# Performance work log

Measured on AMD Instinct MI355X. Metric: run time of the kernel, lower is better.

The kernel has to match this reference:

```python
"""Hybrid diffusion backbone (parallel head groups) over latent tokens with an un-noised context prefix.

Each of DEPTH layers:
  adaLN-modulated RMSNorm -> one combined input projection whose columns are partitioned into
    A: 2-D neighbourhood attention heads (8 x 128; 8x16 clamped grid window plus all context keys
       in one softmax; learned per-head 2-D relative position bias)
    B: Fourier mixing channel groups (4 x 128; real part of the 2-D DFT over positions x group channels)
    C: Hyena order-2 channels (512; centred width-3 short conv gates, two-sided implicit long filters
       applied through rfft / irfft with zero padding to 2L)
  -> per-group RMSNorm, concatenation over groups, one output projection, adaLN gate, residual add;
  adaLN-modulated RMSNorm -> gated MLP with a centred depthwise conv before the activation -> gate, residual.
Context tokens share all layer weights, are modulated by c_ctx and read only context tokens.

Inputs:  x (BATCH, SEQ, D_MODEL), c (BATCH, D_MODEL), ctx (BATCH, CTX_LEN, D_MODEL), c_ctx (D_MODEL,),
         per-layer weights stacked on a leading DEPTH axis.
Output:  (BATCH, SEQ, D_MODEL) latent stream after the final RMSNorm.
"""
import math
import jax
import jax.numpy as jnp
from jax import lax
import numpy as np

D_MODEL = 2048
BATCH = 2
SEQ = 16384
DEPTH = 4

GRID_W = 64
CTX_LEN = 256
D_MIX = D_MODEL
HEAD_DIM = 128
NA_WIDTH = D_MIX // 2
NA_HEADS = NA_WIDTH // HEAD_DIM
NA_KH = 8
NA_KW = 16
FN_WIDTH = D_MIX // 4
FN_GROUPS = 4
FN_GROUP_DIM = FN_WIDTH // FN_GROUPS
HY_WIDTH = D_MIX - NA_WIDTH - FN_WIDTH
HY_ORDER = 2
HY_BANDS = 16
HY_EMB = 1 + 2 * HY_BANDS
HY_FILTER_HIDDEN = 64
HY_FAST_DECAY = 0.3
HY_SLOW_DECAY = 1.5
HY_TARGET = 1e-2
HY_MIN_DECAY = math.log(HY_TARGET) / HY_SLOW_DECAY
HY_MAX_DECAY = math.log(HY_TARGET) / HY_FAST_DECAY
CONV_W = 3
D_FF = 11 * D_MODEL // 4
D_IN = 3 * NA_WIDTH + FN_WIDTH + (HY_ORDER + 1) * HY_WIDTH
N_MOD = 6
EPS = 1e-6


def rmsnorm(x, g):
    xf = x.astype(jnp.float32)
    y = xf * lax.rsqrt(jnp.mean(xf * xf, axis=-1, keepdims=True) + EPS)
    return (y * g.astype(jnp.float32)).astype(x.dtype)


def modulate(h, shift, scale):
    return h * (1 + scale) + shift


def dwconv_centred(x, w, b):
    L = x.shape[1]
    pad = CONV_W // 2
    xp = jnp.pad(x, ((0, 0), (pad, pad), (0, 0)))
    return sum(xp[:, j:j + L] * w[j] for j in range(CONV_W)) + b


def heads(t):
    return t.reshape(*t.shape[:-1], NA_HEADS, HEAD_DIM)


def split_projection(p):
    o1, o2, o3 = NA_WIDTH, 2 * NA_WIDTH, 3 * NA_WIDTH
    o4 = o3 + FN_WIDTH
    return p[..., :o1], p[..., o1:o2], p[..., o2:o3], p[..., o3:o4], p[..., o4:]


def neighbourhood_attention(q, k, v, kc, vc, rpb):
    B, L, H, Dh = q.shape
    rows = L // GRID_W
    kh = min(NA_KH, rows)
    n_loc = kh * NA_KW
    scale = Dh ** -0.5
    col = np.arange(GRID_W)
    col_start = np.clip(col - NA_KW // 2, 0, GRID_W - NA_KW)
    col_idx = col_start[:, None] + np.arange(NA_KW)[None, :]
    dcol = col_idx - col[:, None] + (NA_KW - 1)
    rpb_cols = rpb[:, :, dcol]
    kg = k.reshape(B, rows, GRID_W, H, Dh)
    vg = v.reshape(B, rows, GRID_W, H, Dh)
    q_rows = q.reshape(B, rows, GRID_W, H, Dh).transpose(1, 0, 2, 3, 4)

    def row_block(args):
        r, q_r = args
        r0 = jnp.clip(r - kh // 2, 0, rows - kh)
        k_rows = lax.dynamic_slice_in_dim(kg, r0, kh, axis=1)
        v_rows = lax.dynamic_slice_in_dim(vg, r0, kh, axis=1)
        k_win = jnp.take(k_rows, col_idx, axis=2)
        v_win = jnp.take(v_rows, col_idx, axis=2)
        drow = r0 + jnp.arange(kh) - r + (NA_KH - 1)
        bias = jnp.take(rpb_cols, drow, axis=1).transpose(0, 2, 1, 3)
        s_loc = jnp.einsum("bqhd,biqjhd->bhqij", q_r, k_win).astype(jnp.float32) * scale
        s_loc = s_loc + bias.astype(jnp.float32)
        s_ctx = jnp.einsum("bqhd,bchd->bhqc", q_r, kc).astype(jnp.float32) * scale
        s = jnp.concatenate([s_loc.reshape(B, H, GRID_W, n_loc), s_ctx], axis=-1)
        p = jax.nn.softmax(s, axis=-1).astype(v.dtype)
        p_loc = p[..., :n_loc].reshape(B, H, GRID_W, kh, NA_KW)
        return (jnp.einsum("bhqij,biqjhd->bqhd", p_loc, v_win)
                + jnp.einsum("bhqc,bchd->bqhd", p[..., n_loc:], vc))

    out = lax.map(row_block, (jnp.arange(rows), q_rows))
    return out.transpose(1, 0, 2, 3, 4).reshape(B, L, H * Dh)


def context_attention(qc, kc, vc):
    B, Lc, H, Dh = qc.shape
    s = jnp.einsum("bqhd,bkhd->bhqk", qc, kc).astype(jnp.float32) * (Dh ** -0.5)
    p = jax.nn.softmax(s, axis=-1).astype(vc.dtype)
    return jnp.einsum("bhqk,bkhd->bqhd", p, vc).reshape(B, Lc, H * Dh)


def fourier_mix(f):
    B, L, _ = f.shape
    fg = f.astype(jnp.float32).reshape(B, L, FN_GROUPS, FN_GROUP_DIM)
    y = jnp.fft.fft2(fg, axes=(1, 3), norm="ortho").real
    return y.reshape(B, L, FN_WIDTH).astype(f.dtype)


def hyena_kernel_spectrum(L, w1, b1, w2, b2, w3, freq):
    pos = jnp.arange(L, dtype=jnp.float32)[:, None]
    t = pos / max(L - 1, 1)
    bands = jnp.linspace(1e-4, HY_BANDS - 1, HY_BANDS, dtype=jnp.float32)
    ang = bands * (2.0 * math.pi / L) * pos
    z = jnp.concatenate([t, jnp.cos(ang), -jnp.sin(ang)], axis=-1)
    hdn = jnp.sin(freq * (z @ w1 + b1))
    hdn = jnp.sin(freq * (hdn @ w2 + b2))
    h = (hdn @ w3).astype(jnp.float32).reshape(L, HY_ORDER, 2, HY_WIDTH)
    deltas = jnp.linspace(HY_MIN_DECAY, HY_MAX_DECAY, HY_WIDTH, dtype=jnp.float32)
    h = h * jnp.exp(-t * jnp.abs(deltas))[:, None, None, :]
    hf, hb = h[:, :, 0], h[:, :, 1]
    kernel = jnp.concatenate([hf, jnp.zeros_like(hf[:1]), hb[:0:-1]], axis=0)
    return jnp.fft.rfft(kernel, axis=0)


def long_conv(z, k_spec, bias):
    L = z.shape[1]
    zf = z.astype(jnp.float32)
    y = jnp.fft.irfft(jnp.fft.rfft(zf, n=2 * L, axis=1) * k_spec, n=2 * L, axis=1)[:, :L]
    return (y + zf * bias).astype(z.dtype)


def hyena_mix(u, conv_w, conv_b, k_spec, bias):
    u = dwconv_centred(u, conv_w, conv_b)
    v, x1, x2 = jnp.split(u, HY_ORDER + 1, axis=-1)
    z = x1 * long_conv(v, k_spec[:, 0], bias[0])
    return x2 * long_conv(z, k_spec[:, 1], bias[1])


def merge_groups(a, f, hy, g):
    o1, o2 = NA_WIDTH, NA_WIDTH + FN_WIDTH
    return jnp.concatenate([rmsnorm(a, g[:o1]), rmsnorm(f, g[o1:o2]), rmsnorm(hy, g[o2:])], axis=-1)


def conv_gated_mlp(h, w_up, conv_w, conv_b, w_down):
    gate, up = jnp.split(h @ w_up, 2, axis=-1)
    return (jax.nn.gelu(dwconv_centred(gate, conv_w, conv_b), approximate=True) * up) @ w_down


def setup_inputs(seed: int = 0) -> dict:
    key = jax.random.key(seed)
    ks = jax.random.split(key, 26)

    def nrm(k, shape, s):
        return s * jax.random.normal(k, shape, dtype=jnp.float32)

    def gain(k, shape):
        return 1.0 + 0.02 * jax.random.normal(k, shape, dtype=jnp.float32)

    return {
        "x": nrm(ks[0], (BATCH, SEQ, D_MODEL), 1.0),
        "c": nrm(ks[1], (BATCH, D_MODEL), 1.0),
        "ctx": nrm(ks[2], (BATCH, CTX_LEN, D_MODEL), 1.0),
        "c_ctx": nrm(ks[3], (D_MODEL,), 1.0),
        "ada_w": nrm(ks[4], (DEPTH, D_MODEL, N_MOD * D_MODEL), 0.3 * D_MODEL ** -0.5),
        "ada_b": nrm(ks[5], (DEPTH, N_MOD * D_MODEL), 0.02),
        "norm1_g": gain(ks[6], (DEPTH, D_MODEL)),
        "norm2_g": gain(ks[7], (DEPTH, D_MODEL)),
        "w_in": nrm(ks[8], (DEPTH, D_MODEL, D_IN), D_MODEL ** -0.5),
        "na_rpb": nrm(ks[9], (DEPTH, NA_HEADS, 2 * NA_KH - 1, 2 * NA_KW - 1), 0.02),
        "hy_conv_w": nrm(ks[10], (DEPTH, CONV_W, (HY_ORDER + 1) * HY_WIDTH), CONV_W ** -0.5),
        "hy_conv_b": nrm(ks[11], (DEPTH, (HY_ORDER + 1) * HY_WIDTH), 0.02),
        "hy_w1": nrm(ks[12], (DEPTH, HY_EMB, HY_FILTER_HIDDEN), HY_EMB ** -0.5),
        "hy_b1": nrm(ks[13], (DEPTH, HY_FILTER_HIDDEN), 0.02),
        "hy_w2": nrm(ks[14], (DEPTH, HY_FILTER_HIDDEN, HY_FILTER_HIDDEN), HY_FILTER_HIDDEN ** -0.5),
        "hy_b2": nrm(ks[15], (DEPTH, HY_FILTER_HIDDEN), 0.02),
        "hy_w3": nrm(ks[16], (DEPTH, HY_FILTER_HIDDEN, HY_ORDER * 2 * HY_WIDTH), HY_FILTER_HIDDEN ** -0.5),
        "hy_freq": gain(ks[17], (DEPTH, HY_FILTER_HIDDEN)),
        "hy_bias": nrm(ks[18], (DEPTH, HY_ORDER, HY_WIDTH), 0.1),
        "mix_norm_g": gain(ks[19], (DEPTH, D_MIX)),
        "w_out": nrm(ks[20], (DEPTH, D_MIX, D_MODEL), D_MIX ** -0.5),
        "ffn_w_up": nrm(ks[21], (DEPTH, D_MODEL, 2 * D_FF), D_MODEL ** -0.5),
        "ffn_conv_w": nrm(ks[22], (DEPTH, CONV_W, D_FF), CONV_W ** -0.5),
        "ffn_conv_b": nrm(ks[23], (DEPTH, D_FF), 0.02),
        "ffn_w_down": nrm(ks[24], (DEPTH, D_FF, D_MODEL), D_FF ** -0.5),
        "final_norm_g": gain(ks[25], (D_MODEL,)),
    }


def reference(x, c, ctx, c_ctx, ada_w, ada_b, norm1_g, norm2_g, w_in, na_rpb,
              hy_conv_w, hy_conv_b, hy_w1, hy_b1, hy_w2, hy_b2, hy_w3, hy_freq, hy_bias,
              mix_norm_g, w_out, ffn_w_up, ffn_conv_w, ffn_conv_b, ffn_w_down, final_norm_g):
    L = x.shape[1]
    Lc = ctx.shape[1]
    xc = ctx
    s_lat = jax.nn.silu(c)
    s_ctx = jax.nn.silu(c_ctx)
    for l in range(DEPTH):
        update_ctx = l < DEPTH - 1
        mod = (s_lat @ ada_w[l] + ada_b[l])[:, None, :]
        sh1, sc1, g1, sh2, sc2, g2 = jnp.split(mod, N_MOD, axis=-1)
        mod_c = s_ctx @ ada_w[l] + ada_b[l]
        csh1, csc1, cg1, csh2, csc2, cg2 = jnp.split(mod_c, N_MOD, axis=-1)
        filt = (hy_w1[l], hy_b1[l], hy_w2[l], hy_b2[l], hy_w3[l], hy_freq[l])

        h = modulate(rmsnorm(x, norm1_g[l]), sh1, sc1)
        hc = modulate(rmsnorm(xc, norm1_g[l]), csh1, csc1)
        q, k, v, f, hy = split_projection(h @ w_in[l])
        if update_ctx:
            qc, kc, vc, fc, hyc = split_projection(hc @ w_in[l])
        else:
            kc, vc = jnp.split(hc @ w_in[l][:, NA_WIDTH:3 * NA_WIDTH], 2, axis=-1)
        kc_h, vc_h = heads(kc), heads(vc)
        a = neighbourhood_attention(heads(q), heads(k), heads(v), kc_h, vc_h, na_rpb[l])
        y = merge_groups(a, fourier_mix(f),
                         hyena_mix(hy, hy_conv_w[l], hy_conv_b[l], hyena_kernel_spectrum(L, *filt), hy_bias[l]),
                         mix_norm_g[l])
        x = x + g1 * (y @ w_out[l])
        if update_ctx:
            ac = context_attention(heads(qc), kc_h, vc_h)
            yc = merge_groups(ac, fourier_mix(fc),
                              hyena_mix(hyc, hy_conv_w[l], hy_conv_b[l], hyena_kernel_spectrum(Lc, *filt), hy_bias[l]),
                              mix_norm_g[l])
            xc = xc + cg1 * (yc @ w_out[l])

        ffn = (ffn_w_up[l], ffn_conv_w[l], ffn_conv_b[l], ffn_w_down[l])
        x = x + g2 * conv_gated_mlp(modulate(rmsnorm(x, norm2_g[l]), sh2, sc2), *ffn)
        if update_ctx:
            xc = xc + cg2 * conv_gated_mlp(modulate(rmsnorm(xc, norm2_g[l]), csh2, csc2), *ffn)
    return rmsnorm(x, final_norm_g)
```

## Files before the change

kernel.hip:

```cpp
#include <hip/hip_runtime.h>
#include <cstdio>
#include <cstdint>
namespace pg8 {
#define PG8_LAS __attribute__((address_space(3)))
typedef unsigned short bf16_t;
typedef short bf16x8 __attribute__((ext_vector_type(8)));
typedef float f32x4 __attribute__((ext_vector_type(4)));
typedef unsigned u32x4 __attribute__((ext_vector_type(4)));
constexpr int BM = 256, BK = 64, HALF = 128, HTB = HALF * BK * 2  , STAGE_BYTES = 8 * HTB, NXCD = 8, WGM = 8;

__host__ __device__ __forceinline__ int lds_byte(int r, int c) { const int st = (r >> 4) * 2 + (c >> 5), rr = r & 15, cc = c & 31, ob = rr * 64 + cc * 2; return st * 1024 + (ob ^ (((ob >> 9) & 1) << 5)); }
__host__ __device__ __forceinline__ void stage_rc(int b, int& R, int& C) { const int st = b / 1024, sb = b % 1024, swz = sb ^ (((sb >> 9) & 1) << 5); R = (st >> 1) * 16 + swz / 64; C = (st & 1) * 32 + (swz % 64) / 2; }
__host__ __device__ __forceinline__ int perm32(int rho) { const int n = rho >> 4, i = rho & 15; return 8 * (i >> 2) + 4 * n + (i & 3); }

struct Unit { int pm, pn, type; };

__device__ __forceinline__ void map_unit(int w, int nwg, int nM, int nN, Unit& u) {
    { const int q = nwg / NXCD, r = nwg % NXCD, xcd = w % NXCD, off = w / NXCD; w = (xcd < r ? xcd * (q + 1) : r * (q + 1) + (xcd - r) * q) + off; }
    const int nig = WGM * nN, gid = w / nig, fm = gid * WGM, gsz = (nM - fm) < WGM ? (nM - fm) : WGM;
    u.pm = fm + ((w % nig) % gsz); u.pn = (w % nig) / gsz;
}
struct Sched2 {
    int n1, nM1, nN1, n2, nM2, nN2, G, c; const char *A1, *B1, *A2, *B2; size_t tstep;
    __device__ __forceinline__ bool next(int i, Unit& u) const {
        const long L = (long)i * G + c;
        if (L < n1) { map_unit((int)L, n1, nM1, nN1, u); u.type = 0; return true; }
        if (L < n1 + n2) { map_unit((int)L - n1, n2, nM2, nN2, u); u.type = 1; return true; }
        return false;
    }
    __device__ __forceinline__ const char* a_ptr(const Unit& u) const { return (u.type ? A2 : A1) + (size_t)u.pm * tstep; }
    __device__ __forceinline__ const char* b_ptr(const Unit& u) const { return (u.type ? B2 : B1) + (size_t)u.pn * tstep; }
    __device__ __forceinline__ void a_ready(const Unit&) const {}
    __device__ __forceinline__ void done(const Unit&) const {}
};

struct SchedK {
    int nsub, nN, ksplit, pm0, G, c; const char *A, *B; size_t tstep, kbytes;
    __device__ __forceinline__ bool next(int i, Unit& u) const {
        const long L = (long)i * G + c; if (L >= nsub) return false;
        const int j = (int)L / ksplit; u.type = (int)L % ksplit; u.pm = pm0 + j / nN; u.pn = j % nN; return true;
    }
    __device__ __forceinline__ const char* a_ptr(const Unit& u) const { return A + (size_t)u.pm * tstep + (size_t)u.type * kbytes; }
    __device__ __forceinline__ const char* b_ptr(const Unit& u) const { return B + (size_t)u.pn * tstep + (size_t)u.type * kbytes; }
    __device__ __forceinline__ void a_ready(const Unit&) const {}
    __device__ __forceinline__ void done(const Unit&) const {}
};

__device__ __forceinline__ unsigned cvt_pk_bf16(float lo, float hi) { unsigned r; asm volatile("v_cvt_pk_bf16_f32 %0, %1, %2" : "=v"(r) : "v"(lo), "v"(hi)); return r; }
typedef float f32x2 __attribute__((ext_vector_type(2)));

template <class Epi, class Sched, bool ALIGN_EPI = false, bool SP2 = false>
__device__ __forceinline__ void gemm_phase(PG8_LAS unsigned char* lds, const int Kdim  , const int Klen  , const Sched& S, const Epi& E) {
    int tid_ = threadIdx.x; asm volatile("" : "+v"(tid_));
    const int tid = tid_, wid = __builtin_amdgcn_readfirstlane(tid >> 6), lane = tid & 63, wr = wid >> 2, wc = wid & 3, fr = lane & 15, fq = lane >> 4;
    const int K = Kdim, nt = Klen / BK;
    unsigned voffA[2], voffB[2];
#pragma unroll
    for (int i = 0; i < 2; ++i) { int R, C; stage_rc(tid * 16 + i * 8192, R, C); const int Rb = Epi::PERM ? ((R & ~31) + perm32(R & 31)) : R;
        voffA[i] = (unsigned)(R * K + C) * 2u; voffB[i] = (unsigned)(Rb * K + C) * 2u; }
    const size_t kstep = (size_t)(BK * 2);
    const size_t hstep = (size_t)HALF * K * 2;
    const size_t tstep = 2 * hstep;
    const unsigned ldsw = (unsigned)wid * 1024u;
    const int aoff = lds_byte(wr * 64 + fr, fq * 8), boff = lds_byte(wc * 32 + fr, fq * 8);
#define PG8_SA(b, h) (((b) * 2 + (h)) * HTB)
#define PG8_SB(b, h) ((4 + (b) * 2 + (h)) * HTB)
#define PG8_STAGE(bufoff, gbase, voff) do { _Pragma("unroll") for (int _i = 0; _i < 2; ++_i) \
        __builtin_amdgcn_global_load_lds((const unsigned*)((const char*)(gbase) + (voff)[_i]), (PG8_LAS unsigned*)(lds + (bufoff) + ldsw + _i * 8192), 16, 0, 0); } while (0)
#define PG8_LDA(dst, b, h) do { _Pragma("unroll") for (int m = 0; m < 4; ++m) _Pragma("unroll") for (int k = 0; k < 2; ++k) dst[m][k] = *(const PG8_LAS bf16x8*)(lds + PG8_SA(b, h) + aoff + m * 2048 + k * 1024); } while (0)
#define PG8_LDB(dst, b, h) do { _Pragma("unroll") for (int n = 0; n < 2; ++n) _Pragma("unroll") for (int k = 0; k < 2; ++k) dst[n][k] = *(const PG8_LAS bf16x8*)(lds + PG8_SB(b, h) + boff + n * 2048 + k * 1024); } while (0)
#define PG8_MMA(ai, bj, At, Bt) do { __builtin_amdgcn_s_setprio(1); _Pragma("unroll") for (int m = 0; m < 4; ++m) _Pragma("unroll") for (int n = 0; n < 2; ++n) _Pragma("unroll") for (int k = 0; k < 2; ++k) \
        acc[ai][bj][m][n] = __builtin_amdgcn_mfma_f32_16x16x32_bf16(Bt[n][k], At[m][k], acc[ai][bj][m][n], 0, 0, 0); __builtin_amdgcn_s_setprio(0); } while (0)
#define PG8_WAIT_V(n) asm volatile("s_waitcnt vmcnt(" #n ")" ::: "memory")
#define PG8_WAIT_L(n) asm volatile("s_waitcnt lgkmcnt(" #n ")" ::: "memory")
#define PG8_BAR __builtin_amdgcn_s_barrier()
#define PG8_SCHED __builtin_amdgcn_sched_barrier(0)
    Unit cur, nxt; int ui = 0;
    if (!S.next(0, cur)) return;
    f32x4 acc[2][2][4][2];
#pragma unroll
    for (int a = 0; a < 2; ++a)
#pragma unroll
        for (int b = 0; b < 2; ++b)
#pragma unroll
            for (int m = 0; m < 4; ++m)
#pragma unroll
                for (int n = 0; n < 2; ++n) acc[a][b][m][n] = (f32x4){0.f, 0.f, 0.f, 0.f};
    bf16x8 At[4][2], B0[2][2], B1[2][2];
    const char* cA = S.a_ptr(cur); const char* cB = S.b_ptr(cur);
    S.a_ready(cur);
    if constexpr (SP2) {
        PG8_STAGE(PG8_SB(0, 0), cB, voffB); PG8_STAGE(PG8_SB(0, 1), cB + hstep, voffB); PG8_STAGE(PG8_SA(0, 0), cA, voffA); PG8_STAGE(PG8_SA(0, 1), cA + hstep, voffA);
        if (wr == 1) PG8_BAR;
        PG8_WAIT_V(2); PG8_BAR;
        PG8_STAGE(PG8_SB(1, 0), cB + kstep, voffB); PG8_STAGE(PG8_SA(1, 0), cA + kstep, voffA); PG8_STAGE(PG8_SB(1, 1), cB + hstep + kstep, voffB);
        PG8_WAIT_V(6); PG8_BAR;
    } else {
        PG8_STAGE(PG8_SB(0, 0), cB, voffB); PG8_STAGE(PG8_SA(0, 0), cA, voffA); PG8_STAGE(PG8_SB(0, 1), cB + hstep, voffB); PG8_STAGE(PG8_SA(0, 1), cA + hstep, voffA);
        if (wr == 1) PG8_BAR;
        PG8_WAIT_V(4); PG8_BAR;
        PG8_STAGE(PG8_SB(1, 0), cB + kstep, voffB); PG8_STAGE(PG8_SA(1, 0), cA + kstep, voffA); PG8_STAGE(PG8_SB(1, 1), cB + hstep + kstep, voffB);
        PG8_WAIT_V(6); PG8_BAR;
    }
    for (;;) {
        const bool has_next = S.next(ui + 1, nxt);
        const char* nA = has_next ? S.a_ptr(nxt) : cA; const char* nB = has_next ? S.b_ptr(nxt) : cB;
        for (int t = 0; t < nt; t += 2) {
            const bool last = (t == nt - 2);
            const char* a1 = cA + (size_t)(t + 1) * kstep;
            const char* a2 = last ? nA : cA + (size_t)(t + 2) * kstep; const char* b2 = last ? nB : cB + (size_t)(t + 2) * kstep;
            const char* a3 = a2 + kstep; const char* b3 = b2 + kstep;
            if (last && has_next) S.a_ready(nxt);
            if constexpr (SP2) {
            PG8_LDB(B0, 0, 0); PG8_LDB(B1, 0, 1); PG8_SCHED; PG8_LDA(At, 0, 0); PG8_STAGE(PG8_SA(1, 1), a1 + hstep, voffA);
            PG8_WAIT_V(8); PG8_WAIT_L(0); PG8_BAR; PG8_MMA(0, 0, At, B0); PG8_MMA(0, 1, At, B1); PG8_BAR; PG8_SCHED;
            PG8_LDA(At, 0, 1); PG8_STAGE(PG8_SB(0, 0), b2, voffB); PG8_STAGE(PG8_SB(0, 1), b2 + hstep, voffB); PG8_STAGE(PG8_SA(0, 0), a2, voffA);
            PG8_WAIT_V(8); PG8_WAIT_L(0); PG8_BAR; PG8_MMA(1, 0, At, B0); PG8_MMA(1, 1, At, B1); PG8_BAR; PG8_SCHED;
            PG8_LDB(B0, 1, 0); PG8_LDB(B1, 1, 1); PG8_SCHED; PG8_LDA(At, 1, 0); PG8_STAGE(PG8_SA(0, 1), a2 + hstep, voffA);
            PG8_WAIT_V(8); PG8_WAIT_L(0); PG8_BAR; PG8_MMA(0, 0, At, B0); PG8_MMA(0, 1, At, B1); PG8_BAR; PG8_SCHED;
            PG8_LDA(At, 1, 1); PG8_STAGE(PG8_SB(1, 0), b3, voffB); PG8_STAGE(PG8_SB(1, 1), b3 + hstep, voffB); PG8_STAGE(PG8_SA(1, 0), a3, voffA);
            PG8_WAIT_V(8); PG8_WAIT_L(0); PG8_BAR; PG8_MMA(1, 0, At, B0); PG8_MMA(1, 1, At, B1); PG8_BAR; PG8_SCHED;
            } else {
            PG8_LDB(B0, 0, 0); PG8_SCHED; PG8_LDA(At, 0, 0); PG8_STAGE(PG8_SA(1, 1), a1 + hstep, voffA);
            PG8_WAIT_L(8); PG8_BAR; PG8_WAIT_L(0); PG8_MMA(0, 0, At, B0); PG8_BAR; PG8_SCHED;
            PG8_LDB(B1, 0, 1); PG8_STAGE(PG8_SB(0, 0), b2, voffB);
            PG8_BAR; PG8_WAIT_L(0); PG8_MMA(0, 1, At, B1); PG8_BAR;
            PG8_LDA(At, 0, 1); PG8_STAGE(PG8_SA(0, 0), a2, voffA);
            PG8_BAR; PG8_WAIT_L(0); PG8_MMA(1, 0, At, B0); PG8_BAR; PG8_SCHED;
            PG8_STAGE(PG8_SB(0, 1), b2 + hstep, voffB);
            PG8_WAIT_V(6); PG8_BAR; PG8_MMA(1, 1, At, B1); PG8_BAR;
            PG8_LDB(B0, 1, 0); PG8_SCHED; PG8_LDA(At, 1, 0); PG8_STAGE(PG8_SA(0, 1), a2 + hstep, voffA);
            PG8_WAIT_L(8); PG8_BAR; PG8_WAIT_L(0); PG8_MMA(0, 0, At, B0); PG8_BAR; PG8_SCHED;
            PG8_LDB(B1, 1, 1); PG8_STAGE(PG8_SB(1, 0), b3, voffB);
            PG8_BAR; PG8_WAIT_L(0); PG8_MMA(0, 1, At, B1); PG8_BAR;
            PG8_LDA(At, 1, 1); PG8_STAGE(PG8_SA(1, 0), a3, voffA);
            PG8_BAR; PG8_WAIT_L(0); PG8_MMA(1, 0, At, B0); PG8_BAR; PG8_SCHED;
            PG8_STAGE(PG8_SB(1, 1), b3 + hstep, voffB);
            PG8_WAIT_V(6); PG8_BAR; PG8_MMA(1, 1, At, B1); PG8_BAR;
            }
        }
        if constexpr (ALIGN_EPI) { if (wr == 0) PG8_BAR; }
        if constexpr (!Epi::AFTER_DRAIN) { E(acc, cur, wr, wc, fr, fq); S.done(cur); }
        if (!has_next) break;
#pragma unroll
        for (int a = 0; a < 2; ++a)
#pragma unroll
            for (int b = 0; b < 2; ++b)
#pragma unroll
                for (int m = 0; m < 4; ++m)
#pragma unroll
                    for (int n = 0; n < 2; ++n) acc[a][b][m][n] = (f32x4){0.f, 0.f, 0.f, 0.f};
        cur = nxt; cA = nA; cB = nB; ++ui;
        if constexpr (ALIGN_EPI) { if (wr == 1) PG8_BAR; }
    }
    PG8_WAIT_V(0);
    if constexpr (!ALIGN_EPI) { if (wr == 0) PG8_BAR; }
    PG8_BAR;
    if constexpr (Epi::AFTER_DRAIN) { E.fused(acc, cur, wr, wc, fr, fq, lds, wid, lane); S.done(cur); }
#undef PG8_SA
#undef PG8_SB
#undef PG8_STAGE
#undef PG8_LDA
#undef PG8_LDB
#undef PG8_MMA
#undef PG8_WAIT_V
#undef PG8_WAIT_L
#undef PG8_BAR
#undef PG8_SCHED
}
}

constexpr int NWAVES = 8, NTHR = 512;
constexpr int DM = 2048, BATCH = 2, SEQ = 16384, DEPTH = 4, GRIDW = 64, GROWS = 256, CTXL = 256;
constexpr int NAW = 1024, NHEAD = 8, HDIM = 128, FNW = 512, HYW = 512, DFF = 5632, DIN = 5120, NMOD = 6;
constexpr int ML = BATCH * SEQ, MC = BATCH * CTXL, MT = ML + MC;
constexpr int PML = ML / 256, PMT = MT / 256;
constexpr int NEDGE = MT / 64 * 2;
constexpr float EPS = 1e-6f;
constexpr float LOG2E = 1.4426950408889634f;
constexpr float QSCALE = 0.08838834764831845f * LOG2E;
constexpr float HY_MIN_DECAY = -3.0701134573253945f, HY_MAX_DECAY = -15.350567286626973f;

constexpr size_t MiB = 1u << 20;
constexpr size_t WS_CTL = 0, CTL_ZERO_BYTES = 1 * MiB;
constexpr size_t WS_MOD = 1 * MiB;
constexpr size_t WS_XC = 2 * MiB;
constexpr size_t WS_HFC = 6 * MiB;
constexpr size_t WS_HF = 8 * MiB;
constexpr size_t WS_WIN = WS_HF + 128 * MiB;
constexpr size_t WS_WOUT = WS_WIN + 80 * MiB;
constexpr size_t WS_WUP = WS_WOUT + 32 * MiB;
constexpr size_t WS_WDN = WS_WUP + 176 * MiB;
constexpr size_t WS_H = WS_WDN + 88 * MiB;
constexpr size_t WS_QK = WS_H + 130 * MiB;
constexpr size_t WS_VT = WS_QK + 130 * MiB;
constexpr size_t WS_T32 = WS_VT + 65 * MiB;
constexpr size_t WS_A = WS_T32 + 260 * MiB;
constexpr size_t WS_HID = WS_QK;
constexpr size_t WS_EDGE = WS_A + 65 * MiB;
constexpr size_t EDGE_ELEMS = (size_t)NEDGE * DFF;
constexpr size_t WS_KS = WS_EDGE + 68 * MiB;
constexpr size_t WS_SLAB = WS_KS + 64 * MiB;
constexpr size_t WS_END = WS_SLAB + 16 * MiB;
static_assert((size_t)MT * DFF * 2 <= WS_EDGE - WS_QK, "hidden overlay");
static_assert(3 * EDGE_ELEMS * 4 <= 68 * MiB, "edge buffers");
static_assert((size_t)MT * DM * 2 == 130 * MiB && (size_t)1024 * MT * 2 == 65 * MiB && (size_t)2048 * MT * 4 == 260 * MiB, "sizes");
constexpr int CW_BAR = 4096;

constexpr int RING_BYTES = 131072;
constexpr int XTRA_OFF = RING_BYTES, XTRA_BYTES = 28672;
constexpr int MISC_OFF = XTRA_OFF + XTRA_BYTES;
constexpr int TW_OFF = XTRA_OFF + 24576;
constexpr int ATT_KC_OFF = 0, ATT_KC_PITCH = 272, ATT_VC_OFF = 256 * ATT_KC_PITCH, ATT_VC_PITCH = 528, ATT_BIAS_OFF = ATT_VC_OFF + 128 * ATT_VC_PITCH;
static_assert(ATT_BIAS_OFF + 8 * 465 * 4 <= TW_OFF, "attention LDS map");
constexpr int LDS_BYTES = MISC_OFF + 256;

#define GAS __attribute__((address_space(1)))
#define LAS __attribute__((address_space(3)))
typedef unsigned short bf16;
typedef unsigned v4u __attribute__((ext_vector_type(4)));
typedef unsigned v2u __attribute__((ext_vector_type(2)));
typedef float f32x4 __attribute__((ext_vector_type(4)));
typedef float f32x2 __attribute__((ext_vector_type(2)));
typedef short bf16x8 __attribute__((ext_vector_type(8)));
#define LDS_WAIT() asm volatile("s_waitcnt lgkmcnt(0)" ::: "memory")
__device__ __forceinline__ unsigned f2bf(float f) { unsigned u = __builtin_bit_cast(unsigned, f); return (u + 0x7fffu + ((u >> 16) & 1u)) >> 16; }
__device__ __forceinline__ unsigned pk2(float lo, float hi) { return f2bf(lo) | (f2bf(hi) << 16); }
__device__ __forceinline__ float bf2f(unsigned short b) { return __builtin_bit_cast(float, (unsigned)b << 16); }
__device__ __forceinline__ f32x2 cmul(f32x2 a, f32x2 b) { return (f32x2){a.x * b.x - a.y * b.y, a.x * b.y + a.y * b.x}; }
__device__ __forceinline__ f32x2 cconj(f32x2 a) { return (f32x2){a.x, -a.y}; }
__device__ __forceinline__ float lane_read(float v, int src_lane) { return __builtin_bit_cast(float, __builtin_amdgcn_ds_bpermute(src_lane << 2, __builtin_bit_cast(int, v))); }
template <int CTRL> __device__ __forceinline__ float dpp_ror(float v) { return __builtin_bit_cast(float, __builtin_amdgcn_update_dpp(0, __builtin_bit_cast(int, v), CTRL, 0xf, 0xf, false)); }
__device__ __forceinline__ float wave_sum(float v, int lane) {
#pragma unroll
    for (int o = 1; o < 64; o <<= 1) v += lane_read(v, lane ^ o);
    return v;
}
__device__ __forceinline__ float gelu_tanh(float x) {
    const float t = x * (1.0f + 0.044715f * x * x) * (-2.302208198f);
    const float e = __builtin_amdgcn_exp2f(t);
    return x * __builtin_amdgcn_rcpf(1.0f + e);
}
#define XB_LAS_DEFINED
#define XB_TMO      128
#define XB_XCNT(j)  (256  + 64 * (j))
#define XB_XSUB(j)  (1280 + 64 * (j))
#define XB_XGEN(j)  (2304 + 64 * (j))
#define XB_TOP      3328
#define XB_TOPGEN   3392
#define XCD_BAR_WORDS 3456
#define XB_SPIN_CAP (1u << 18)

__device__ __forceinline__ unsigned xb_ld(unsigned* p)              { return __hip_atomic_load(p, __ATOMIC_RELAXED, __HIP_MEMORY_SCOPE_AGENT); }
__device__ __forceinline__ unsigned xb_add(unsigned* p, unsigned v) { return __hip_atomic_fetch_add(p, v, __ATOMIC_RELAXED, __HIP_MEMORY_SCOPE_AGENT); }
__device__ __forceinline__ unsigned xb_xcc_id() { return (unsigned)__builtin_amdgcn_s_getreg((3 << 11) | 20) & 0xFu; }
#define XB_SPIN(cond, bar) do { unsigned _sp = 0; while (cond) { __builtin_amdgcn_s_sleep(1); \
    if ((++_sp & 255u) == 0u) { if (xb_ld(&(bar)[XB_TMO])) break; if (_sp > XB_SPIN_CAP) { atomicAdd(&(bar)[XB_TMO], 1u); break; } } } } while (0)

struct XcdBarrier {
    unsigned* bar; unsigned x;
    volatile LAS unsigned* st;
};

__device__ __forceinline__ XcdBarrier xcd_barrier_post(unsigned* bar, volatile LAS unsigned* st) {
    XcdBarrier b; b.bar = bar; b.x = xb_xcc_id(); b.st = st;
    if (threadIdx.x == 0) (void)xb_add(&bar[XB_XCNT(b.x)], 1u);
    return b;
}
__device__ __forceinline__ void xcd_barrier_complete(unsigned* bar, unsigned x, unsigned& nloc, unsigned& nx) {
    const unsigned G = gridDim.x * gridDim.y * gridDim.z;
    unsigned sum, cnt, mine, sp = 0u;
    for (;;) {
        sum = 0u; cnt = 0u; mine = 0u;
#pragma unroll
        for (unsigned j = 0; j < 16; ++j) { const unsigned c = xb_ld(&bar[XB_XCNT(j)]); sum += c; cnt += (c > 0u) ? 1u : 0u; mine = (j == x) ? c : mine; }
        if (sum == G) break;
        __builtin_amdgcn_s_sleep(1);
        if ((++sp & 255u) == 0u) { if (xb_ld(&bar[XB_TMO])) break; if (sp > XB_SPIN_CAP) { atomicAdd(&bar[XB_TMO], 1u); break; } }
    }
    nloc = mine > 0u ? mine : 1u; nx = cnt > 0u ? cnt : 1u;
}

__device__ __forceinline__ void xcd_barrier(const XcdBarrier& b) {
    asm volatile("s_waitcnt vmcnt(0)" ::: "memory");
    __syncthreads();
    if (threadIdx.x == 0) {
        unsigned* bar = b.bar;
        __builtin_amdgcn_s_waitcnt(0);
        unsigned nloc = b.st[0], nx = b.st[1];
        if (nloc == 0u) { xcd_barrier_complete(bar, b.x, nloc, nx); b.st[0] = nloc; b.st[1] = nx; }
        const unsigned old = xb_add(&bar[XB_XSUB(b.x)], 1u);
        const unsigned gen = old / nloc;
        if (old + 1u == (gen + 1u) * nloc) {
            __builtin_amdgcn_fence(__ATOMIC_RELEASE, "agent");
            asm volatile("s_waitcnt vmcnt(0)" ::: "memory");
            const unsigned og = xb_add(&bar[XB_TOP], 1u);
            const unsigned tg = og / nx;
            if (og + 1u == (tg + 1u) * nx) xb_add(&bar[XB_TOPGEN], 1u);
            else XB_SPIN(xb_ld(&bar[XB_TOPGEN]) == tg, bar);
            __builtin_amdgcn_fence(__ATOMIC_ACQUIRE, "agent");
            xb_add(&bar[XB_XGEN(b.x)], 1u);
            asm volatile("s_waitcnt vmcnt(0)" ::: "memory");
        } else {
            XB_SPIN(xb_ld(&bar[XB_XGEN(b.x)]) == gen, bar);
            __builtin_amdgcn_fence(__ATOMIC_ACQUIRE, "agent");
            asm volatile("s_waitcnt vmcnt(0)" ::: "memory");
        }
    }
    __syncthreads();
}


struct Args { const GAS float* in[26]; GAS float* out; GAS unsigned char* ws; };
struct Frame {
    LAS unsigned char* lds;
    int tid, lane, wave;
    int vcu, G;
    GAS unsigned char* ws;
    GAS float* out;
};
typedef const float* cfptr_t;
__device__ __forceinline__ const GAS float* in_ptr(int k) { asm volatile("" : "+s"(k));
    const __attribute__((address_space(4))) cfptr_t* kp = (const __attribute__((address_space(4))) cfptr_t*)__builtin_amdgcn_kernarg_segment_ptr(); return (const GAS float*)kp[k]; }
enum { I_x, I_c, I_ctx, I_c_ctx, I_ada_w, I_ada_b, I_norm1_g, I_norm2_g, I_w_in, I_na_rpb, I_hy_conv_w, I_hy_conv_b, I_hy_w1, I_hy_b1, I_hy_w2, I_hy_b2, I_hy_w3, I_hy_freq, I_hy_bias,
       I_mix_norm_g, I_w_out, I_ffn_w_up, I_ffn_conv_w, I_ffn_conv_b, I_ffn_w_down, I_final_norm_g };
#define IN(name) in_ptr(I_##name)
#define WSP(T, off) ((GAS T*)(F.ws + (off)))

__device__ __forceinline__ void pa_adaln(Frame& F) {
    LAS float* sv = (LAS float*)F.lds;
    LAS float* red = (LAS float*)(F.lds + 3 * DM * 4);
    const GAS float* p_c = IN(c); const GAS float* p_cc = IN(c_ctx); const GAS float* p_aw = IN(ada_w); const GAS float* p_ab = IN(ada_b);
    for (int i = F.tid; i < 3 * DM; i += NTHR) { const int s = i / DM, k = i % DM; const float v = s < 2 ? p_c[s * DM + k] : p_cc[k]; sv[i] = v / (1.0f + __expf(-v)); }
    __syncthreads();
    GAS float* MOD = WSP(float, WS_MOD);
    const int cg = F.tid & 63, ks = F.tid >> 6;
    for (int item = F.vcu; item < DEPTH * 48; item += F.G) {
        const int l = item / 48, j0 = (item % 48) * 256;
        const GAS float* wp = p_aw + ((size_t)l * DM + ks * 256) * (NMOD * DM) + j0 + 4 * cg;
        f32x4 a0 = {0.f, 0.f, 0.f, 0.f}, a1 = a0, a2 = a0;
#pragma unroll 8
        for (int kk = 0; kk < 256; ++kk) {
            const f32x4 w = *(const GAS f32x4*)(wp + (size_t)kk * (NMOD * DM));
            const float s0 = sv[ks * 256 + kk], s1 = sv[DM + ks * 256 + kk], s2 = sv[2 * DM + ks * 256 + kk];
            a0 += w * s0; a1 += w * s1; a2 += w * s2;
        }
        *(LAS f32x4*)(red + (ks * 3 + 0) * 256 + 4 * cg) = a0; *(LAS f32x4*)(red + (ks * 3 + 1) * 256 + 4 * cg) = a1; *(LAS f32x4*)(red + (ks * 3 + 2) * 256 + 4 * cg) = a2;
        __syncthreads();
        if (F.tid < 192) {
            const int s = F.tid >> 6, cc = F.tid & 63;
            f32x4 t = *(const GAS f32x4*)(p_ab + (size_t)l * (NMOD * DM) + j0 + 4 * cc);
#pragma unroll
            for (int q = 0; q < 8; ++q) t += *(LAS f32x4*)(red + (q * 3 + s) * 256 + 4 * cc);
            *(GAS f32x4*)(MOD + ((size_t)l * 3 + s) * (NMOD * DM) + j0 + 4 * cc) = t;
        }
        __syncthreads();
    }
}
__device__ __forceinline__ void transpose_item(const GAS float* W, int K, int N, GAS bf16* WT, int k0, int n0, int drow0, LAS float* scr, int lane) {
#pragma unroll 8
    for (int i = 0; i < 32; ++i) { const int kk = 2 * i + (lane >> 5); scr[kk * 33 + (lane & 31)] = W[(size_t)(k0 + kk) * N + n0 + (lane & 31)]; }
    LDS_WAIT(); asm volatile("" ::: "memory");
    const int c = lane & 7;
#pragma unroll
    for (int j = 0; j < 4; ++j) { const int n = (lane >> 3) + 8 * j; const LAS float* s = scr + (8 * c) * 33 + n;
        v4u o; o.x = pk2(s[0 * 33], s[1 * 33]); o.y = pk2(s[2 * 33], s[3 * 33]); o.z = pk2(s[4 * 33], s[5 * 33]); o.w = pk2(s[6 * 33], s[7 * 33]);
        *(GAS v4u*)(WT + (size_t)(drow0 + n) * K + k0 + 8 * c) = o; }
    LDS_WAIT(); asm volatile("" ::: "memory");
}
__device__ __forceinline__ void pa_ctx_copy(Frame& F) {
    const GAS f32x4* src = (const GAS f32x4*)IN(ctx); GAS f32x4* dst = WSP(f32x4, WS_XC);
    for (int i = F.vcu * NTHR + F.tid; i < MC * DM / 4; i += F.G * NTHR) dst[i] = src[i];
}
__device__ __forceinline__ void pa_weights(Frame& F) {
    const GAS float* p_win = IN(w_in); const GAS float* p_wout = IN(w_out); const GAS float* p_wup = IN(ffn_w_up); const GAS float* p_wdn = IN(ffn_w_down);
    {
        LAS float* wt = (LAS float*)F.lds;
        LAS float* tab = (LAS float*)(F.lds + 64 * 129 * 4);
        if (F.tid < 128) tab[F.tid] = cospif((float)F.tid * (1.0f / 64.0f));
        for (int item = F.vcu; item < DEPTH * 4 * 32; item += F.G) {
            const int l = item >> 7, g = (item >> 5) & 3, k0 = (item & 31) * 64;
            __syncthreads();
            for (int i = F.tid; i < 64 * 128; i += NTHR) { const int kk = i >> 7, cc = i & 127; wt[kk * 129 + cc] = p_win[((size_t)l * DM + k0 + kk) * DIN + 3072 + g * 128 + cc]; }
            __syncthreads();
            const int kk = F.tid & 63;
            GAS bf16* dst = WSP(bf16, WS_WIN) + ((size_t)l * DIN + 3072 + g * 128) * DM + k0 + kk;
            for (int i = 0; i < 16; ++i) {
                const int mp = (F.tid >> 6) + 8 * i;
                const int mm = mp <= 64 ? mp : mp - 64, sh = mp <= 64 ? 0 : 96;
                float a = 0.f;
                const int add = mp <= 64 ? 0 : 32; (void)sh;
#pragma unroll 8
                for (int cc = 0; cc < 128; ++cc) a += wt[kk * 129 + cc] * tab[(mm * cc + add) & 127];
                dst[(size_t)mp * DM] = (bf16)f2bf(a);
            }
        }
        __syncthreads();
    }
    LAS float* scr = (LAS float*)(F.lds + F.wave * 16384);
    const int gw = F.vcu * NWAVES + F.wave, NGW = F.G * NWAVES;
    constexpr int I_IN = 32 * 144, I_OUT = 32 * 64, I_UP = 32 * 352, I_DN = 88 * 64, I_L = I_IN + I_OUT + I_UP + I_DN;
    for (int it = gw; it < DEPTH * I_L; it += NGW) {
        const int l = it / I_L; int r = it % I_L;
        if (r < I_IN) { const int kb = r / 144; int nb = r % 144; if (nb >= 96) nb += 16;
            transpose_item(p_win + (size_t)l * DM * DIN, DM, DIN, WSP(bf16, WS_WIN) + (size_t)l * DIN * DM, kb * 64, nb * 32, nb * 32, scr, F.lane); continue; }
        r -= I_IN;
        if (r < I_OUT) { const int kb = r / 64, nb = r % 64;
            transpose_item(p_wout + (size_t)l * DM * DM, DM, DM, WSP(bf16, WS_WOUT) + (size_t)l * DM * DM, kb * 64, nb * 32, nb * 32, scr, F.lane); continue; }
        r -= I_OUT;
        if (r < I_UP) { const int kb = r / 352, nb = r % 352; const int n0 = nb * 32;
            const int drow = n0 < DFF ? (n0 >> 7) * 256 + (n0 & 127) : ((n0 - DFF) >> 7) * 256 + 128 + ((n0 - DFF) & 127);
            transpose_item(p_wup + (size_t)l * DM * 2 * DFF, DM, 2 * DFF, WSP(bf16, WS_WUP) + (size_t)l * 2 * DFF * DM, kb * 64, n0, drow, scr, F.lane); continue; }
        r -= I_UP;
        { const int kb = r / 64, nb = r % 64;
            transpose_item(p_wdn + (size_t)l * DFF * DM, DFF, DM, WSP(bf16, WS_WDN) + (size_t)l * DM * DFF, kb * 64, nb * 32, nb * 32, scr, F.lane); }
    }
}

__device__ __forceinline__ void norm_phase(Frame& F, int l, int which, bool with_ctx, int nslab) {
    const GAS float* gain = (which ? IN(norm2_g) : IN(norm1_g)) + (size_t)l * DM;
    const GAS float* MOD = WSP(float, WS_MOD) + (size_t)l * 3 * (NMOD * DM);
    const bool first = (l == 0 && which == 0);
    const GAS float* xl = first ? IN(x) : F.out; const GAS float* xc = first ? IN(ctx) : WSP(float, WS_XC);
    GAS bf16* H = WSP(bf16, WS_H);
    const int gw = F.vcu * NWAVES + F.wave, NGW = F.G * NWAVES, nrows = with_ctx ? MT : ML;
    for (int row = gw; row < nrows; row += NGW) {
        const int s = row < SEQ ? 0 : row < ML ? 1 : 2;
        const GAS float* xr = row < ML ? xl + (size_t)row * DM : xc + (size_t)(row - ML) * DM;
        const GAS float* shp = MOD + (size_t)s * (NMOD * DM) + (which ? 3 : 0) * DM; const GAS float* scp = shp + DM;
        f32x4 v[8]; float ss = 0.f;
#pragma unroll
        for (int j = 0; j < 8; ++j) v[j] = *(const GAS f32x4*)(xr + 4 * (F.lane + 64 * j));
        if (row >= ML && nslab > 0) {
            const GAS float* sl = WSP(float, WS_SLAB) + (size_t)(row - ML) * DM; GAS float* xw = WSP(float, WS_XC) + (size_t)(row - ML) * DM;
            for (int ks = 0; ks < nslab; ++ks)
#pragma unroll
                for (int j = 0; j < 8; ++j) v[j] += *(const GAS f32x4*)(sl + (size_t)ks * MC * DM + 4 * (F.lane + 64 * j));
#pragma unroll
            for (int j = 0; j < 8; ++j) *(GAS f32x4*)(xw + 4 * (F.lane + 64 * j)) = v[j];
        }
#pragma unroll
        for (int j = 0; j < 8; ++j) ss += (v[j].x * v[j].x + v[j].y * v[j].y) + (v[j].z * v[j].z + v[j].w * v[j].w);
        const float rstd = 1.0f / sqrtf(wave_sum(ss, F.lane) * (1.0f / DM) + EPS);
        GAS bf16* hr = H + (size_t)row * DM;
#pragma unroll
        for (int j = 0; j < 8; ++j) { const int k = 4 * (F.lane + 64 * j);
            const f32x4 g = *(const GAS f32x4*)(gain + k), sc = *(const GAS f32x4*)(scp + k), sh = *(const GAS f32x4*)(shp + k);
            const f32x4 y = (v[j] * rstd * g) * (1.0f + sc) + sh;
            v2u o; o.x = pk2(y.x, y.y); o.y = pk2(y.z, y.w); *(GAS v2u*)(hr + k) = o; }
    }
}
__device__ __forceinline__ void final_norm_phase(Frame& F) {
    const GAS float* p_g = IN(final_norm_g);
    const int gw = F.vcu * NWAVES + F.wave, NGW = F.G * NWAVES;
    for (int row = gw; row < ML; row += NGW) {
        GAS float* xr = F.out + (size_t)row * DM;
        f32x4 v[8]; float ss = 0.f;
#pragma unroll
        for (int j = 0; j < 8; ++j) { v[j] = *(const GAS f32x4*)(xr + 4 * (F.lane + 64 * j)); ss += (v[j].x * v[j].x + v[j].y * v[j].y) + (v[j].z * v[j].z + v[j].w * v[j].w); }
        const float rstd = 1.0f / sqrtf(wave_sum(ss, F.lane) * (1.0f / DM) + EPS);
#pragma unroll
        for (int j = 0; j < 8; ++j) { const int k = 4 * (F.lane + 64 * j); *(GAS f32x4*)(xr + k) = v[j] * rstd * *(const GAS f32x4*)(p_g + k); }
    }
}

__device__ __forceinline__ void filter_phase(Frame& F, int l, bool with_ctx) {
    LAS float* h1 = (LAS float*)F.lds;
    LAS float* h2 = (LAS float*)(F.lds + 64 * 65 * 4);
    const GAS float* w1 = IN(hy_w1) + (size_t)l * 33 * 64; const GAS float* b1 = IN(hy_b1) + (size_t)l * 64;
    const GAS float* w2 = IN(hy_w2) + (size_t)l * 64 * 64; const GAS float* b2 = IN(hy_b2) + (size_t)l * 64;
    const GAS float* w3 = IN(hy_w3) + (size_t)l * 64 * 2048; const GAS float* fq = IN(hy_freq) + (size_t)l * 64;
    const int nitems = with_ctx ? 288 : 256;
    for (int item = F.vcu; item < nitems; item += F.G) {
        const bool isc = item >= 256; const int Lq = isc ? CTXL : SEQ; const int n0 = (isc ? (item - 256) >> 3 : item) * 64;
        const int ck_lo = isc ? (item & 7) : 0, ck_hi = isc ? ck_lo + 1 : 8;
        const int p = F.tid & 63, jg = F.wave;
        const float pos = (float)(n0 + p), t = pos / (float)(Lq - 1);
        __syncthreads();
        {
            float zf[33]; zf[0] = t;
#pragma unroll
            for (int i = 0; i < 16; ++i) { const float band = 1e-4f + (float)i * ((15.0f - 1e-4f) / 15.0f); const float ang = band * (6.283185307179586f / (float)Lq) * pos; zf[1 + i] = cosf(ang); zf[17 + i] = -sinf(ang); }
#pragma unroll 1
            for (int jj = 0; jj < 8; ++jj) { const int j = jg * 8 + jj; float a = b1[j];
#pragma unroll
                for (int i = 0; i < 33; ++i) a += zf[i] * w1[i * 64 + j];
                h1[p * 65 + j] = sinf(fq[j] * a); }
        }
        __syncthreads();
#pragma unroll 1
        for (int jj = 0; jj < 8; ++jj) { const int j = jg * 8 + jj; float a = b2[j];
#pragma unroll 8
            for (int i = 0; i < 64; ++i) a += h1[p * 65 + i] * w2[i * 64 + j];
            h2[p * 65 + j] = sinf(fq[j] * a); }
        __syncthreads();
        GAS float* dst = isc ? WSP(float, WS_HFC) : WSP(float, WS_HF);
        LAS float* w3s = (LAS float*)(F.lds + 2 * 64 * 65 * 4);
        for (int ck = ck_lo; ck < ck_hi; ++ck) {
            __syncthreads();
#pragma unroll 4
            for (int i = F.tid; i < 64 * 64; i += NTHR) { const int jr = i >> 6, c4 = (i & 63) * 4; *(LAS f32x4*)(w3s + jr * 256 + c4) = *(const GAS f32x4*)(w3 + (size_t)jr * 2048 + ck * 256 + c4); }
            __syncthreads();
            f32x4 a[8];
#pragma unroll
            for (int q = 0; q < 8; ++q) a[q] = (f32x4){0.f, 0.f, 0.f, 0.f};
#pragma unroll 2
            for (int i = 0; i < 64; ++i) { const float hvi = h2[p * 65 + i]; const LAS f32x4* wr = (const LAS f32x4*)(w3s + i * 256 + jg * 32);
#pragma unroll
                for (int q = 0; q < 8; ++q) a[q] += wr[q] * hvi; }
#pragma unroll
            for (int q = 0; q < 8; ++q)
#pragma unroll
                for (int e = 0; e < 4; ++e) { const int col = ck * 256 + jg * 32 + q * 4 + e, ch = col & 511;
                    const float delta = fabsf(HY_MIN_DECAY + (HY_MAX_DECAY - HY_MIN_DECAY) * ((float)ch / 511.0f));
                    const float val = a[q][e] * __expf(-t * delta); const int n = n0 + p;
                    if (col & 512) dst[(size_t)col * Lq + ((Lq - n) & (Lq - 1))] = n == 0 ? 0.f : val;
                    else dst[(size_t)col * Lq + n] = val; }
        }
    }
}

struct EpiIn {
    static constexpr bool PERM = true, AFTER_DRAIN = false;
    GAS bf16* QK; GAS bf16* VT; GAS float* T32;
    __device__ __forceinline__ void operator()(pg8::f32x4 (&acc)[2][2][4][2], const pg8::Unit& u, int wr_, int wc_, int fr_, int fq_) const {
        int t_ = threadIdx.x; asm volatile("" : "+v"(t_));
        const int fr = t_ & 15, fq = (t_ >> 4) & 3, wc = (t_ >> 6) & 3, wr = t_ >> 8; (void)wr_; (void)wc_; (void)fr_; (void)fq_;
        const int row0 = u.pm * 256 + wr * 64 + fr, col0 = u.pn * 256 + wc * 32 + 8 * fq;
        if (u.type == 0) {
            const float sc = u.pn < 4 ? QSCALE : 1.0f;
#pragma unroll
            for (int ai = 0; ai < 2; ++ai)
#pragma unroll
                for (int m = 0; m < 4; ++m) { GAS bf16* rowp = QK + (size_t)(row0 + ai * 128 + m * 16) * 2048 + col0;
#pragma unroll
                    for (int bj = 0; bj < 2; ++bj) { const pg8::f32x4 v0 = acc[ai][bj][m][0] * sc, v1 = acc[ai][bj][m][1] * sc;
                        v4u w; w.x = pg8::cvt_pk_bf16(v0[0], v0[1]); w.y = pg8::cvt_pk_bf16(v0[2], v0[3]); w.z = pg8::cvt_pk_bf16(v1[0], v1[1]); w.w = pg8::cvt_pk_bf16(v1[2], v1[3]);
                        *(GAS v4u*)(rowp + bj * 128) = w; } }
        } else if (u.pm < 4) {
#pragma unroll
            for (int ai = 0; ai < 2; ++ai)
#pragma unroll
                for (int m = 0; m < 4; ++m) { GAS bf16* rowp = VT + (size_t)(row0 + ai * 128 + m * 16) * MT + col0;
#pragma unroll
                    for (int bj = 0; bj < 2; ++bj) { const pg8::f32x4 v0 = acc[ai][bj][m][0], v1 = acc[ai][bj][m][1];
                        v4u w; w.x = pg8::cvt_pk_bf16(v0[0], v0[1]); w.y = pg8::cvt_pk_bf16(v0[2], v0[3]); w.z = pg8::cvt_pk_bf16(v1[0], v1[1]); w.w = pg8::cvt_pk_bf16(v1[2], v1[3]);
                        *(GAS v4u*)(rowp + bj * 128) = w; } }
        } else {
#pragma unroll
            for (int ai = 0; ai < 2; ++ai)
#pragma unroll
                for (int m = 0; m < 4; ++m) { GAS float* rowp = T32 + (size_t)(row0 - 1024 + ai * 128 + m * 16) * MT + col0;
#pragma unroll
                    for (int bj = 0; bj < 2; ++bj) { *(GAS pg8::f32x4*)(rowp + bj * 128) = acc[ai][bj][m][0]; *(GAS pg8::f32x4*)(rowp + bj * 128 + 4) = acc[ai][bj][m][1]; } }
        }
    }
};
struct EpiRes {
    static constexpr bool PERM = false, AFTER_DRAIN = false;
    const GAS float* base_l; const GAS float* base_c; GAS float* out_l; GAS float* out_c; const GAS float* gate;
    __device__ __forceinline__ void operator()(pg8::f32x4 (&acc)[2][2][4][2], const pg8::Unit& u, int wr_, int wc_, int fr_, int fq_) const {
        int t_ = threadIdx.x; asm volatile("" : "+v"(t_));
        const int fr = t_ & 15, fq = (t_ >> 4) & 3, wc = (t_ >> 6) & 3, wr = t_ >> 8; (void)wr_; (void)wc_; (void)fr_; (void)fq_;
        const int row0 = u.pm * 256 + wr * 64 + fr, col0 = u.pn * 256 + wc * 32 + 4 * fq;
        const int s = u.pm < PML / 2 ? 0 : u.pm < PML ? 1 : 2;
        const GAS float* bs = u.pm < PML ? base_l + (size_t)row0 * DM : base_c + (size_t)(row0 - ML) * DM;
        GAS float* os = u.pm < PML ? out_l + (size_t)row0 * DM : out_c + (size_t)(row0 - ML) * DM;
        pg8::f32x4 gv[2][2];
#pragma unroll
        for (int bj = 0; bj < 2; ++bj)
#pragma unroll
            for (int n = 0; n < 2; ++n) gv[bj][n] = *(const GAS pg8::f32x4*)(gate + (size_t)s * (NMOD * DM) + col0 + bj * 128 + n * 16);
#pragma unroll
        for (int ai = 0; ai < 2; ++ai)
#pragma unroll
            for (int m = 0; m < 4; ++m) { const size_t off = (size_t)(ai * 128 + m * 16) * DM + col0;
#pragma unroll
                for (int bj = 0; bj < 2; ++bj)
#pragma unroll
                    for (int n = 0; n < 2; ++n) { const pg8::f32x4 b = *(const GAS pg8::f32x4*)(bs + off + bj * 128 + n * 16);
                        *(GAS pg8::f32x4*)(os + off + bj * 128 + n * 16) = b + gv[bj][n] * acc[ai][bj][m][n]; }
                asm volatile("" ::: "memory"); }
    }
};
struct EpiSlab {
    static constexpr bool PERM = false, AFTER_DRAIN = false;
    GAS float* slab; const GAS float* gate;
    __device__ __forceinline__ void operator()(pg8::f32x4 (&acc)[2][2][4][2], const pg8::Unit& u, int wr_, int wc_, int fr_, int fq_) const {
        int t_ = threadIdx.x; asm volatile("" : "+v"(t_));
        const int fr = t_ & 15, fq = (t_ >> 4) & 3, wc = (t_ >> 6) & 3, wr = t_ >> 8; (void)wr_; (void)wc_; (void)fr_; (void)fq_;
        const int row0 = u.pm * 256 + wr * 64 + fr - ML, col0 = u.pn * 256 + wc * 32 + 4 * fq;
        pg8::f32x4 gv[2][2];
#pragma unroll
        for (int bj = 0; bj < 2; ++bj)
#pragma unroll
            for (int n = 0; n < 2; ++n) gv[bj][n] = *(const GAS pg8::f32x4*)(gate + (size_t)2 * (NMOD * DM) + col0 + bj * 128 + n * 16);
        GAS float* sb = slab + (size_t)u.type * MC * DM;
#pragma unroll
        for (int ai = 0; ai < 2; ++ai)
#pragma unroll
            for (int m = 0; m < 4; ++m) { GAS float* os = sb + (size_t)(row0 + ai * 128 + m * 16) * DM + col0;
#pragma unroll
                for (int bj = 0; bj < 2; ++bj)
#pragma unroll
                    for (int n = 0; n < 2; ++n) *(GAS pg8::f32x4*)(os + bj * 128 + n * 16) = gv[bj][n] * acc[ai][bj][m][n]; }
    }
};
struct EpiUp {
    static constexpr bool PERM = true, AFTER_DRAIN = false;
    GAS bf16* HID; GAS float* EG; GAS float* EP; GAS float* EU; const GAS float* cw; const GAS float* cb;
    __device__ __forceinline__ void operator()(pg8::f32x4 (&acc)[2][2][4][2], const pg8::Unit& u, int wr_, int wc_, int fr_, int fq_) const {
        int t_ = threadIdx.x; asm volatile("" : "+v"(t_));
        const int fr = t_ & 15, fq = (t_ >> 4) & 3, wc = (t_ >> 6) & 3, wr = t_ >> 8; (void)wr_; (void)wc_; (void)fr_; (void)fq_;
        const unsigned hc0 = (unsigned)(u.pn * 128 + wc * 32 + 8 * fq);
        const bool e0 = fr == 0, e3 = fr == 15;
        __builtin_amdgcn_sched_barrier(0);
#pragma unroll
        for (int ai = 0; ai < 2; ++ai) {
            const int rbase = u.pm * 256 + ai * 128 + wr * 64;
            const unsigned eb0 = (unsigned)((rbase >> 6) << 1) * (unsigned)DFF, eb3 = eb0 + (unsigned)DFF;
#pragma unroll
            for (int n = 0; n < 2; ++n) {
                const unsigned hc = hc0 + 4u * (unsigned)n;
                const pg8::f32x4 w0 = *(const GAS pg8::f32x4*)&cw[hc], w1 = *(const GAS pg8::f32x4*)&cw[(unsigned)DFF + hc], w2 = *(const GAS pg8::f32x4*)&cw[2u * (unsigned)DFF + hc], bb = *(const GAS pg8::f32x4*)&cb[hc];
                if (e0) { *(GAS pg8::f32x4*)&EG[eb0 + hc] = acc[ai][0][0][n]; *(GAS pg8::f32x4*)&EU[eb0 + hc] = acc[ai][1][0][n]; }
                if (e3) { *(GAS pg8::f32x4*)&EG[eb3 + hc] = acc[ai][0][3][n]; *(GAS pg8::f32x4*)&EU[eb3 + hc] = acc[ai][1][3][n]; }
#pragma unroll
                for (int j = 0; j < 4; ++j) {
                    float pr[4], nx[4], gg[4];
#pragma unroll
                    for (int m = 0; m < 4; ++m) { gg[m] = acc[ai][0][m][n][j]; pr[m] = dpp_ror<0x121>(gg[m]); nx[m] = dpp_ror<0x12F>(gg[m]); }
#pragma unroll
                    for (int m = 0; m < 4; ++m) {
                        const float pv = fr > 0 ? pr[m] : (m > 0 ? pr[m > 0 ? m - 1 : 0] : 0.f);
                        const float nv = fr < 15 ? nx[m] : (m < 3 ? nx[m < 3 ? m + 1 : 3] : 0.f);
                        const float cv = w0[j] * pv + w1[j] * gg[m] + w2[j] * nv + bb[j];
                        if (m == 0) { if (e0) EP[eb0 + hc + (unsigned)j] = cv; } if (m == 3) { if (e3) EP[eb3 + hc + (unsigned)j] = cv; }
                        acc[ai][0][m][n][j] = gelu_tanh(cv) * acc[ai][1][m][n][j];
                    }
                }
                asm volatile("" ::: "memory"); __builtin_amdgcn_sched_barrier(0);
            }
#pragma unroll
            for (int m = 0; m < 4; ++m) {
                if (!((m == 0 && e0) || (m == 3 && e3))) {
                    const pg8::f32x4 v0 = acc[ai][0][m][0], v1 = acc[ai][0][m][1];
                    v4u w; w.x = pg8::cvt_pk_bf16(v0[0], v0[1]); w.y = pg8::cvt_pk_bf16(v0[2], v0[3]); w.z = pg8::cvt_pk_bf16(v1[0], v1[1]); w.w = pg8::cvt_pk_bf16(v1[2], v1[3]);
                    *(GAS v4u*)&HID[(unsigned)(rbase + m * 16 + fr) * (unsigned)DFF + hc0] = w;
                }
            }
        }
    }
};
__device__ __forceinline__ void edge_fix_phase(Frame& F, int l, bool with_ctx) {
    const GAS float* EG = WSP(float, WS_EDGE); const GAS float* EP = EG + EDGE_ELEMS; const GAS float* EU = EP + EDGE_ELEMS;
    const GAS float* cw = IN(ffn_conv_w) + (size_t)l * 3 * DFF;
    GAS bf16* HID = WSP(bf16, WS_HID);
    const int ne = with_ctx ? NEDGE : ML / 64 * 2, total = ne * (DFF / 4);
    for (int i = F.vcu * NTHR + F.tid; i < total; i += F.G * NTHR) {
        const int e = i / (DFF / 4), c = (i % (DFF / 4)) * 4;
        const int r = (e >> 1) * 64 + (e & 1) * 63;
        f32x4 p = *(const GAS f32x4*)(EP + (size_t)e * DFF + c);
        if (e & 1) { const int nr = r + 1; if (nr != SEQ && nr != ML && nr != ML + CTXL && nr != MT) p += *(const GAS f32x4*)(cw + 2 * DFF + c) * *(const GAS f32x4*)(EG + (size_t)(e + 1) * DFF + c); }
        else { if (r != 0 && r != SEQ && r != ML && r != ML + CTXL) p += *(const GAS f32x4*)(cw + c) * *(const GAS f32x4*)(EG + (size_t)(e - 1) * DFF + c); }
        const f32x4 up = *(const GAS f32x4*)(EU + (size_t)e * DFF + c);
        v2u o; o.x = pk2(gelu_tanh(p.x) * up.x, gelu_tanh(p.y) * up.y); o.y = pk2(gelu_tanh(p.z) * up.z, gelu_tanh(p.w) * up.w);
        *(GAS v2u*)(HID + (size_t)r * DFF + c) = o;
    }
}

#define MFMA16(a, b, c) __builtin_amdgcn_mfma_f32_16x16x32_bf16((a), (b), (c), 0, 0, 0)
struct AttnK { bf16x8 kf[2][4]; };
struct AttnV { bf16x8 vf[8]; };
__device__ __forceinline__ void attn_load_k(AttnK& C, const GAS bf16* kbase  , int q, int g) {
#pragma unroll
    for (int T = 0; T < 2; ++T) { const unsigned koff = (unsigned)((8 * (q >> 2) + 4 * T + (q & 3)) * 2048 + 8 * g);
#pragma unroll
        for (int dc = 0; dc < 4; ++dc) C.kf[T][dc] = *(const GAS bf16x8*)(kbase + koff + 32 * dc); }
}
__device__ __forceinline__ void attn_load_v(AttnV& C, const GAS bf16* vbase  , int q, int g) {
    const unsigned voff = (unsigned)(q * MT + 8 * g);
#pragma unroll
    for (int dt = 0; dt < 8; ++dt) { const GAS bf16* vrow = vbase + (size_t)dt * 16 * MT; C.vf[dt] = *(const GAS bf16x8*)(vrow + voff); }
}
__device__ __forceinline__ void attn_load_k_ctx(AttnK& C, const LAS unsigned char* KC, int cc, int q, int g) {
#pragma unroll
    for (int T = 0; T < 2; ++T) { const int kk = 8 * (q >> 2) + 4 * T + (q & 3);
#pragma unroll
        for (int dc = 0; dc < 4; ++dc) C.kf[T][dc] = *(const LAS bf16x8*)(KC + (32 * cc + kk) * ATT_KC_PITCH + (32 * dc + 8 * g) * 2); }
}
__device__ __forceinline__ void attn_load_v_ctx(AttnV& C, const LAS unsigned char* VC, int cc, int q, int g) {
#pragma unroll
    for (int dt = 0; dt < 8; ++dt) C.vf[dt] = *(const LAS bf16x8*)(VC + (16 * dt + q) * ATT_VC_PITCH + (32 * cc + 8 * g) * 2);
}
__device__ __forceinline__ void attn_compute(const AttnK& C, const AttnV& V, const bf16x8 (&qf)[4], f32x4 (&o)[8], float& mrun, float& lsum, int lane, int g,
                                             bool masked, int keycol0, int cs, const LAS float* brow  , int cq) {
    f32x4 s[2];
#pragma unroll
    for (int T = 0; T < 2; ++T) { s[T] = (f32x4){0.f, 0.f, 0.f, 0.f};
#pragma unroll
        for (int dc = 0; dc < 4; ++dc) s[T] = MFMA16(C.kf[T][dc], qf[dc], s[T]); }
    if (masked) {
#pragma unroll
        for (int T = 0; T < 2; ++T)
#pragma unroll
            for (int i = 0; i < 4; ++i) { const int keycol = keycol0 + 8 * g + 4 * T + i; const bool ok = keycol >= cs && keycol < cs + 16;
                const int dcol = keycol - cq + 15; const float bv = brow[ok ? dcol : 0];
                s[T][i] = ok ? s[T][i] + bv : -1e30f; }
    }
    float cm = fmaxf(fmaxf(fmaxf(s[0][0], s[0][1]), fmaxf(s[0][2], s[0][3])), fmaxf(fmaxf(s[1][0], s[1][1]), fmaxf(s[1][2], s[1][3])));
    cm = fmaxf(cm, lane_read(cm, lane ^ 16)); cm = fmaxf(cm, lane_read(cm, lane ^ 32));
    const float mnew = fmaxf(mrun, cm), alpha = __builtin_amdgcn_exp2f(mrun - mnew);
    mrun = mnew;
    float p[8]; float ps = 0.f;
#pragma unroll
    for (int T = 0; T < 2; ++T)
#pragma unroll
        for (int i = 0; i < 4; ++i) { p[4 * T + i] = __builtin_amdgcn_exp2f(s[T][i] - mnew); ps += p[4 * T + i]; }
    lsum = lsum * alpha + ps;
    v4u pw; pw.x = pg8::cvt_pk_bf16(p[0], p[1]); pw.y = pg8::cvt_pk_bf16(p[2], p[3]); pw.z = pg8::cvt_pk_bf16(p[4], p[5]); pw.w = pg8::cvt_pk_bf16(p[6], p[7]);
    const bf16x8 pf = __builtin_bit_cast(bf16x8, pw);
#pragma unroll
    for (int dt = 0; dt < 8; ++dt) { o[dt] = o[dt] * alpha; o[dt] = MFMA16(V.vf[dt], pf, o[dt]); }
}
__device__ __forceinline__ void attn_tile(Frame& F, bool is_lat, int b, int h, int r, int c0, int qrow0, const LAS float* bias_h) {
    const GAS bf16* QK = WSP(bf16, WS_QK); const GAS bf16* VT = WSP(bf16, WS_VT); GAS bf16* A = WSP(bf16, WS_A);
    const int q = F.lane & 15, g = F.lane >> 4;
    bf16x8 qf[4];
    { const GAS bf16* qp = QK + (size_t)(qrow0 + q) * 2048 + h * 128 + 8 * g;
#pragma unroll
      for (int dc = 0; dc < 4; ++dc) qf[dc] = *(const GAS bf16x8*)(qp + 32 * dc); }
    f32x4 o[8];
#pragma unroll
    for (int dt = 0; dt < 8; ++dt) o[dt] = (f32x4){0.f, 0.f, 0.f, 0.f};
    float mrun = -1e30f, lsum = 0.f;
    const int r0 = min(max(r - 4, 0), GROWS - 8), kc0 = min(max(c0 - 8, 0), 32), cq = c0 + q, cs = min(max(cq - 8, 0), 48);
    const GAS bf16* kh = QK + 1024 + h * 128; const GAS bf16* vh = VT + (size_t)(h * 128) * MT;
#define ATT_TOK(c) ((c) < 8 ? b * SEQ + (r0 + (c)) * GRIDW + kc0 : ML + b * CTXL + 32 * ((c) - 8))
#define ATT_LOADK(C, c) do { if ((c) < 8) { const int tok_ = ATT_TOK(c); attn_load_k(C, kh + (size_t)tok_ * 2048, q, g); } else attn_load_k_ctx(C, F.lds + ATT_KC_OFF, (c) - 8, q, g); } while (0)
#define ATT_LOADV(C, c) do { if ((c) < 8) { const int tok_ = ATT_TOK(c); attn_load_v(C, vh + tok_, q, g); } else attn_load_v_ctx(C, F.lds + ATT_VC_OFF, (c) - 8, q, g); } while (0)
#define ATT_COMP(C, V, c) attn_compute(C, V, qf, o, mrun, lsum, F.lane, g, (c) < 8, kc0, cs, bias_h + (r0 + ((c) < 8 ? (c) : 0) - r + 7) * 31, cq)
    AttnK KA, KB; AttnV VV;
    const int cbeg = is_lat ? 0 : 8;
    ATT_LOADK(KA, cbeg);
    for (int c = cbeg; c < 16; c += 2) {
        ATT_LOADV(VV, c); ATT_LOADK(KB, c + 1); __builtin_amdgcn_sched_barrier(0);
        ATT_COMP(KA, VV, c); __builtin_amdgcn_sched_barrier(0);
        ATT_LOADV(VV, c + 1); if (c + 2 < 16) ATT_LOADK(KA, c + 2);
        __builtin_amdgcn_sched_barrier(0);
        ATT_COMP(KB, VV, c + 1); __builtin_amdgcn_sched_barrier(0);
    }
#undef ATT_TOK
#undef ATT_LOADK
#undef ATT_LOADV
#undef ATT_COMP
    lsum += lane_read(lsum, F.lane ^ 16); lsum += lane_read(lsum, F.lane ^ 32);
    const float inv = 1.0f / lsum;
    GAS bf16* ap = A + (size_t)(qrow0 + q) * 1024 + h * 128 + 4 * g;
#pragma unroll
    for (int dt = 0; dt < 8; ++dt) { v2u w; w.x = pg8::cvt_pk_bf16(o[dt][0] * inv, o[dt][1] * inv); w.y = pg8::cvt_pk_bf16(o[dt][2] * inv, o[dt][3] * inv); *(GAS v2u*)(ap + 16 * dt) = w; }
}
__device__ __forceinline__ void attn_phase(Frame& F, int l, bool with_ctx) {
    LAS float* bias = (LAS float*)(F.lds + ATT_BIAS_OFF);
    const GAS float* p_rpb = IN(na_rpb) + (size_t)l * NHEAD * 465;
    for (int i = F.tid; i < NHEAD * 465; i += NTHR) bias[i] = p_rpb[i] * LOG2E;
    const GAS bf16* QK = WSP(bf16, WS_QK); const GAS bf16* VT = WSP(bf16, WS_VT);
    for (int wgi = F.vcu; wgi < 256; wgi += F.G) {
        const int bh = wgi >> 4, b = bh >> 3, h = bh & 7, sub = wgi & 15;
        __syncthreads();
#pragma unroll 4
        for (int i = F.tid; i < 256 * 16; i += NTHR) { const int row = i >> 4, pc = i & 15;
            *(LAS v4u*)(F.lds + ATT_KC_OFF + row * ATT_KC_PITCH + pc * 16) = *(const GAS v4u*)(QK + (size_t)(ML + b * CTXL + row) * 2048 + 1024 + h * 128 + 8 * pc); }
#pragma unroll 4
        for (int i = F.tid; i < 128 * 32; i += NTHR) { const int row = i >> 5, pc = i & 31;
            *(LAS v4u*)(F.lds + ATT_VC_OFF + row * ATT_VC_PITCH + pc * 16) = *(const GAS v4u*)(VT + (size_t)(h * 128 + row) * MT + ML + b * CTXL + 8 * pc); }
        __syncthreads();
        const int rb = sub * 2 + (F.wave >> 2), c0 = 16 * (F.wave & 3);
        for (int rr = 0; rr < 8; ++rr) { const int r = rb * 8 + rr; attn_tile(F, true, b, h, r, c0, b * SEQ + r * GRIDW + c0, bias + h * 465); }
        if (with_ctx) {
            if ((F.wave & 3) == 0) { const int t = sub; if ((F.wave >> 2) == (t & 1)) attn_tile(F, false, b, h, 0, 0, ML + b * CTXL + 16 * t, bias + h * 465); }
        }
    }
    __syncthreads();
}

constexpr int FFTN = 16384, FFT_PHYS = FFTN + FFTN / 16;
__device__ __forceinline__ int phys(int i) { return i + ((i >> 6) << 2); }
__device__ __forceinline__ f32x2 tw32k(const LAS f32x2* TH, const LAS f32x2* TL, int n) { return cmul(TH[n >> 7], TL[n & 127]); }
template <bool INV> __device__ __forceinline__ void r4(f32x2& x0, f32x2& x1, f32x2& x2, f32x2& x3) {
    const f32x2 a = x0 + x2, c = x0 - x2, b = x1 + x3, e = x1 - x3;
    const f32x2 d = INV ? (f32x2){-e.y, e.x} : (f32x2){e.y, -e.x};
    x0 = a + b; x1 = c + d; x2 = a - b; x3 = c - d;
}
template <bool INV> __device__ __forceinline__ void dft16(f32x2 (&x)[16]) {
#pragma unroll
    for (int b = 0; b < 4; ++b) r4<INV>(x[b], x[4 + b], x[8 + b], x[12 + b]);
    const float sg = INV ? -1.f : 1.f;
    const f32x2 W1 = {0.92387953251f, -0.38268343236f * sg}, W2 = {0.70710678118f, -0.70710678118f * sg}, W3 = {0.38268343236f, -0.92387953251f * sg},
                W4 = {0.f, -1.f * sg}, W6 = {-0.70710678118f, -0.70710678118f * sg}, W9 = {-0.92387953251f, 0.38268343236f * sg};
    x[5] = cmul(x[5], W1); x[9] = cmul(x[9], W2); x[13] = cmul(x[13], W3);
    x[6] = cmul(x[6], W2); x[10] = cmul(x[10], W4); x[14] = cmul(x[14], W6);
    x[7] = cmul(x[7], W3); x[11] = cmul(x[11], W6); x[15] = cmul(x[15], W9);
#pragma unroll
    for (int c = 0; c < 4; ++c) r4<INV>(x[4 * c], x[4 * c + 1], x[4 * c + 2], x[4 * c + 3]);
}
template <bool INV> __device__ __forceinline__ void bfly16(f32x2 (&x)[16], const LAS f32x2* TH, const LAS f32x2* TL, int tw) {
    f32x2 W = tw32k(TH, TL, tw); if (INV) W.y = -W.y;
    if (INV) { f32x2 p = W;
#pragma unroll
        for (int q = 1; q < 16; ++q) { x[q] = cmul(x[q], p); if (q < 15) p = cmul(p, W); } }
    dft16<INV>(x);
    if (!INV) { f32x2 p = W;
#pragma unroll
        for (int r = 1; r < 16; ++r) { x[4 * (r & 3) + (r >> 2)] = cmul(x[4 * (r & 3) + (r >> 2)], p); if (r < 15) p = cmul(p, W); } }
}
template <bool INV> __device__ __forceinline__ void pass16(LAS f32x2* X, const LAS f32x2* TH, const LAS f32x2* TL, int base, int stride, int tw) {
    f32x2 x[16];
#pragma unroll
    for (int q = 0; q < 16; ++q) x[q] = X[base + q * stride];
    bfly16<INV>(x, TH, TL, tw);
#pragma unroll
    for (int c = 0; c < 4; ++c)
#pragma unroll
        for (int d = 0; d < 4; ++d) X[base + (c + 4 * d) * stride] = x[4 * c + d];
}
template <bool INV> __device__ __forceinline__ void pass16_s4(LAS f32x2* X, const LAS f32x2* TH, const LAS f32x2* TL, int blk, int h) {
    LAS f32x4* P = (LAS f32x4*)(X + blk * 68 + 2 * h);
    f32x2 xa[16], xb[16];
#pragma unroll
    for (int q = 0; q < 16; ++q) { const f32x4 v = P[2 * q]; xa[q] = (f32x2){v.x, v.y}; xb[q] = (f32x2){v.z, v.w}; }
    bfly16<INV>(xa, TH, TL, (2 * h) * 512); bfly16<INV>(xb, TH, TL, (2 * h + 1) * 512);
#pragma unroll
    for (int c = 0; c < 4; ++c)
#pragma unroll
        for (int d = 0; d < 4; ++d) P[2 * (c + 4 * d)] = (f32x4){xa[4 * c + d].x, xa[4 * c + d].y, xb[4 * c + d].x, xb[4 * c + d].y};
}
template <bool INV> __device__ __forceinline__ void pass4_s1(LAS f32x2* X, int b) {
    LAS f32x4* P = (LAS f32x4*)(X + 4 * b + ((b >> 4) << 2));
    const f32x4 u = P[0], v = P[1];
    f32x2 x0 = {u.x, u.y}, x1 = {u.z, u.w}, x2 = {v.x, v.y}, x3 = {v.z, v.w};
    r4<INV>(x0, x1, x2, x3);
    P[0] = (f32x4){x0.x, x0.y, x1.x, x1.y}; P[1] = (f32x4){x2.x, x2.y, x3.x, x3.y};
}
__device__ __forceinline__ void fft_fwd(LAS f32x2* X, const LAS f32x2* TH, const LAS f32x2* TL, int tid) {
#pragma unroll 1
    for (int i = 0; i < 2; ++i) { const int j = tid + NTHR * i; pass16<false>(X, TH, TL, j + ((j >> 6) << 2), 1088, 2 * j); }
    __syncthreads();
#pragma unroll 1
    for (int i = 0; i < 2; ++i) { const int b = tid + NTHR * i, j = b & 63, blk = b >> 6; pass16<false>(X, TH, TL, blk * 1088 + j, 68, 32 * j); }
    __syncthreads();
    pass16_s4<false>(X, TH, TL, tid >> 1, tid & 1);
    __syncthreads();
#pragma unroll 2
    for (int i = 0; i < 8; ++i) pass4_s1<false>(X, tid + NTHR * i);
    __syncthreads();
}
__device__ __forceinline__ void fft_inv(LAS f32x2* X, const LAS f32x2* TH, const LAS f32x2* TL, int tid) {
#pragma unroll 2
    for (int i = 0; i < 8; ++i) pass4_s1<true>(X, tid + NTHR * i);
    __syncthreads();
    pass16_s4<true>(X, TH, TL, tid >> 1, tid & 1);
    __syncthreads();
#pragma unroll 1
    for (int i = 0; i < 2; ++i) { const int b = tid + NTHR * i, j = b & 63, blk = b >> 6; pass16<true>(X, TH, TL, blk * 1088 + j, 68, 32 * j); }
    __syncthreads();
#pragma unroll 1
    for (int i = 0; i < 2; ++i) { const int j = tid + NTHR * i; pass16<true>(X, TH, TL, j + ((j >> 6) << 2), 1088, 2 * j); }
    __syncthreads();
}
__device__ __forceinline__ int freq_pos(int k) { return phys(((k & 15) << 10) | (((k >> 4) & 15) << 6) | (((k >> 8) & 15) << 2) | (k >> 12)); }

__device__ __forceinline__ float conv3(const GAS float* p, int n, int Lq, float w0, float w1, float w2, float bb) {
    float a = p[n] * w1 + bb; if (n > 0) a += p[n - 1] * w0; if (n < Lq - 1) a += p[n + 1] * w2; return a;
}
__device__ __forceinline__ f32x4 conv3v(const GAS float* p, int n0, int Lq, float w0, float w1, float w2, float bb) {
    const f32x4 c = *(const GAS f32x4*)(p + n0); const float l = n0 > 0 ? p[n0 - 1] : 0.f, r = n0 + 4 < Lq ? p[n0 + 4] : 0.f;
    return (f32x4){w0 * l + w1 * c.x + w2 * c.y + bb, w0 * c.x + w1 * c.y + w2 * c.z + bb, w0 * c.y + w1 * c.z + w2 * c.w + bb, w0 * c.z + w1 * c.w + w2 * r + bb};
}
__device__ __forceinline__ void tw4(const LAS f32x2* TH, const LAS f32x2* TL, int n0, f32x2 (&w)[4]) {
    const f32x2 th = TH[n0 >> 7]; const LAS f32x4* tl = (const LAS f32x4*)(TL + (n0 & 127)); const f32x4 a = tl[0], b = tl[1];
    w[0] = cmul(th, (f32x2){a.x, a.y}); w[1] = cmul(th, (f32x2){a.z, a.w}); w[2] = cmul(th, (f32x2){b.x, b.y}); w[3] = cmul(th, (f32x2){b.z, b.w});
}

#define LT() ({ int lt_ = tid; asm volatile("" : "+v"(lt_)); lt_; })
__device__ __forceinline__ void hyena_latent(Frame& F, int l, int ch, LAS f32x2* X, const LAS f32x2* TH, const LAS f32x2* TL, GAS f32x2* KS) {
    GAS float* T32 = WSP(float, WS_T32);
    GAS float* hv = T32 + (size_t)(512 + ch) * MT; const GAS float* hx1 = T32 + (size_t)(1024 + ch) * MT; const GAS float* hx2 = T32 + (size_t)(1536 + ch) * MT;
    const GAS float* cw = IN(hy_conv_w) + (size_t)l * 3 * 1536; const GAS float* cb = IN(hy_conv_b) + (size_t)l * 1536;
    const GAS float* HF = WSP(float, WS_HF); const GAS float* p_hb = IN(hy_bias) + (size_t)l * 2 * HYW + ch;
    const int tid = F.tid;
    constexpr int KR = 6;
    GAS f32x4* KS4 = (GAS f32x4*)KS; GAS f32x4* KE4 = KS4 + FFTN / 2;
    f32x4 kreg[2 * KR];
    for (int o = 0; o < 2; ++o) {
        const GAS float* hf = HF + (size_t)(o * 1024 + ch) * SEQ; const GAS float* hbr = HF + (size_t)(o * 1024 + 512 + ch) * SEQ;
        const float bias = p_hb[o * HYW];
        const float vw0 = cw[ch], vw1 = cw[1536 + ch], vw2 = cw[3072 + ch], vbb = cb[ch];
        const GAS float* hx = o == 0 ? hx1 : hx2; const int xo = o == 0 ? 512 : 1024;
        const float xw0 = cw[xo + ch], xw1 = cw[1536 + xo + ch], xw2 = cw[3072 + xo + ch], xbb = cb[xo + ch];
        for (int par = 0; par < 2; ++par) {
#pragma unroll
            for (int i = 0; i < 8; ++i) { const int g = LT() + NTHR * i, n0 = 4 * g; const f32x4 f = *(const GAS f32x4*)(hf + n0), bk = *(const GAS f32x4*)(hbr + n0);
                LAS f32x4* XP = (LAS f32x4*)(X + phys(n0));
                if (par == 0) { XP[0] = (f32x4){f.x + bk.x, 0.f, f.y + bk.y, 0.f}; XP[1] = (f32x4){f.z + bk.z, 0.f, f.w + bk.w, 0.f}; }
                else { f32x2 w[4]; tw4(TH, TL, n0, w); const f32x4 d = f - bk;
                    XP[0] = (f32x4){w[0].x * d.x, w[0].y * d.x, w[1].x * d.y, w[1].y * d.y}; XP[1] = (f32x4){w[2].x * d.z, w[2].y * d.z, w[3].x * d.w, w[3].y * d.w}; } }
            __syncthreads();
            fft_fwd(X, TH, TL, tid);
#pragma unroll
            for (int i = 0; i < 8; ++i) { const int g = LT() + NTHR * i; const LAS f32x4* XP = (const LAS f32x4*)(X + phys(4 * g)); if (i < KR) { kreg[2 * i] = XP[0]; kreg[2 * i + 1] = XP[1]; } else { KS4[2 * g] = XP[0]; KS4[2 * g + 1] = XP[1]; } }
            __syncthreads();
#pragma unroll 2
            for (int i = 0; i < 8; ++i) { const int g = LT() + NTHR * i, n0 = 4 * g;
                f32x4 z0, z1; if (o == 0) { z0 = conv3v(hv, n0, SEQ, vw0, vw1, vw2, vbb); z1 = conv3v(hv + SEQ, n0, SEQ, vw0, vw1, vw2, vbb); } else { z0 = *(const GAS f32x4*)(hv + n0); z1 = *(const GAS f32x4*)(hv + SEQ + n0); }
                LAS f32x4* XP = (LAS f32x4*)(X + phys(n0));
                if (par == 0) { XP[0] = (f32x4){z0.x, z1.x, z0.y, z1.y}; XP[1] = (f32x4){z0.z, z1.z, z0.w, z1.w}; }
                else { f32x2 w[4]; tw4(TH, TL, n0, w);
                    const f32x2 a0 = cmul((f32x2){z0.x, z1.x}, w[0]), a1 = cmul((f32x2){z0.y, z1.y}, w[1]), a2 = cmul((f32x2){z0.z, z1.z}, w[2]), a3 = cmul((f32x2){z0.w, z1.w}, w[3]);
                    XP[0] = (f32x4){a0.x, a0.y, a1.x, a1.y}; XP[1] = (f32x4){a2.x, a2.y, a3.x, a3.y}; } }
            __syncthreads();
#if defined(PROBE_FFTCORE)
            fft_fwd(X, TH, TL, tid); fft_inv(X, TH, TL, tid);
            for (int i = 0; i < 8; ++i) { const int g = LT() + NTHR * i; LAS f32x4* XP = (LAS f32x4*)(X + phys(4 * g)); XP[0] = XP[0] * (1.0f / 16384.0f); XP[1] = XP[1] * (1.0f / 16384.0f); }
            __syncthreads();
#endif
            fft_fwd(X, TH, TL, tid);
#pragma unroll
            for (int i = 0; i < 8; ++i) { const int g = LT() + NTHR * i; LAS f32x4* XP = (LAS f32x4*)(X + phys(4 * g)); f32x4 k0, k1; if (i < KR) { k0 = kreg[2 * i]; k1 = kreg[2 * i + 1]; } else { k0 = KS4[2 * g]; k1 = KS4[2 * g + 1]; } const f32x4 u0 = XP[0], u1 = XP[1];
                const f32x2 a0 = cmul((f32x2){u0.x, u0.y}, (f32x2){k0.x, k0.y}), a1 = cmul((f32x2){u0.z, u0.w}, (f32x2){k0.z, k0.w}), a2 = cmul((f32x2){u1.x, u1.y}, (f32x2){k1.x, k1.y}), a3 = cmul((f32x2){u1.z, u1.w}, (f32x2){k1.z, k1.w});
                XP[0] = (f32x4){a0.x, a0.y, a1.x, a1.y}; XP[1] = (f32x4){a2.x, a2.y, a3.x, a3.y};
                if (i & 1) asm volatile("" ::: "memory"); }
            __syncthreads();
            fft_inv(X, TH, TL, tid);
            if (par == 0) {
#pragma unroll
                for (int i = 0; i < 8; ++i) { const int g = LT() + NTHR * i; const LAS f32x4* XP = (const LAS f32x4*)(X + phys(4 * g)); KE4[2 * g] = XP[0]; KE4[2 * g + 1] = XP[1]; }
                __syncthreads();
            }
        }
#pragma unroll 4
        for (int i = 0; i < 8; ++i) { const int g = LT() + NTHR * i, n0 = 4 * g;
            f32x4 z0, z1; if (o == 0) { z0 = conv3v(hv, n0, SEQ, vw0, vw1, vw2, vbb); z1 = conv3v(hv + SEQ, n0, SEQ, vw0, vw1, vw2, vbb); } else { z0 = *(const GAS f32x4*)(hv + n0); z1 = *(const GAS f32x4*)(hv + SEQ + n0); }
            const f32x4 g0 = conv3v(hx, n0, SEQ, xw0, xw1, xw2, xbb), g1 = conv3v(hx + SEQ, n0, SEQ, xw0, xw1, xw2, xbb);
            const f32x4 e0 = KE4[2 * g], e1 = KE4[2 * g + 1];
            LAS f32x4* XP = (LAS f32x4*)(X + phys(n0)); const f32x4 u0 = XP[0], u1 = XP[1];
            f32x2 w[4]; tw4(TH, TL, n0, w);
            const f32x2 c0 = cmul((f32x2){u0.x, u0.y}, cconj(w[0])), c1 = cmul((f32x2){u0.z, u0.w}, cconj(w[1])), c2 = cmul((f32x2){u1.x, u1.y}, cconj(w[2])), c3 = cmul((f32x2){u1.z, u1.w}, cconj(w[3]));
            const float sc = 1.0f / 32768.0f;
            const f32x2 y0 = ((f32x2){e0.x, e0.y} + c0) * sc + (f32x2){z0.x, z1.x} * bias, y1 = ((f32x2){e0.z, e0.w} + c1) * sc + (f32x2){z0.y, z1.y} * bias,
                        y2 = ((f32x2){e1.x, e1.y} + c2) * sc + (f32x2){z0.z, z1.z} * bias, y3 = ((f32x2){e1.z, e1.w} + c3) * sc + (f32x2){z0.w, z1.w} * bias;
            XP[0] = (f32x4){g0.x * y0.x, g0.y * y1.x, g0.z * y2.x, g0.w * y3.x};
            XP[1] = (f32x4){g1.x * y0.y, g1.y * y1.y, g1.z * y2.y, g1.w * y3.y}; }
        __syncthreads();
#pragma unroll
        for (int i = 0; i < 8; ++i) { const int g = LT() + NTHR * i, n0 = 4 * g; const LAS f32x4* XP = (const LAS f32x4*)(X + phys(n0)); *(GAS f32x4*)(hv + n0) = XP[0]; *(GAS f32x4*)(hv + SEQ + n0) = XP[1]; }
        __syncthreads();
    }
}
__device__ __forceinline__ void fourier_latent(Frame& F, int b, int gq, int m, LAS f32x2* X, const LAS f32x2* TH, const LAS f32x2* TL) {
    GAS float* T32 = WSP(float, WS_T32);
    GAS float* ra = T32 + (size_t)(gq * 128 + m) * MT + b * SEQ; GAS float* rb = T32 + (size_t)(gq * 128 + 64 + m) * MT + b * SEQ;
    const int tid = F.tid;
#pragma unroll
    for (int i = 0; i < 8; ++i) { const int g = LT() + NTHR * i, n0 = 4 * g; const f32x4 a = *(const GAS f32x4*)(ra + n0), c = *(const GAS f32x4*)(rb + n0);
        LAS f32x4* XP = (LAS f32x4*)(X + phys(n0)); XP[0] = (f32x4){a.x, c.x, a.y, c.y}; XP[1] = (f32x4){a.z, c.z, a.w, c.w}; }
    __syncthreads();
    fft_fwd(X, TH, TL, tid);
    const float sc = 6.9053396600248786e-4f;
#pragma unroll 2
    for (int i = 0; i < 8; ++i) { const int g = LT() + NTHR * i, k0 = 4 * g; f32x4 oa, ob;
#pragma unroll
        for (int e = 0; e < 4; ++e) { const int k = k0 + e; const f32x2 u = X[freq_pos(k)], v = X[freq_pos((FFTN - k) & (FFTN - 1))];
            if (m != 0) { oa[e] = u.x * sc; ob[e] = v.x * sc; } else { oa[e] = (u.x + v.x) * (0.5f * sc); ob[e] = (u.y + v.y) * (0.5f * sc); } }
        *(GAS f32x4*)(ra + k0) = oa; *(GAS f32x4*)(rb + k0) = ob; }
    __syncthreads();
}
__device__ __forceinline__ void hyena_ctx(Frame& F, int l, int ch, LAS float* S) {
    GAS float* T32 = WSP(float, WS_T32);
    GAS float* hv = T32 + (size_t)(512 + ch) * MT + ML; const GAS float* hx1 = T32 + (size_t)(1024 + ch) * MT + ML; const GAS float* hx2 = T32 + (size_t)(1536 + ch) * MT + ML;
    const GAS float* cw = IN(hy_conv_w) + (size_t)l * 3 * 1536; const GAS float* cb = IN(hy_conv_b) + (size_t)l * 1536;
    const GAS float* HFC = WSP(float, WS_HFC); const GAS float* p_hb = IN(hy_bias) + (size_t)l * 2 * HYW + ch;
    LAS float* zb = S; LAS float* hfl = S + 512; LAS float* hbl = S + 768;
    const int n = F.tid & 255, b = F.tid >> 8;
    __syncthreads();
    zb[b * 256 + n] = conv3(hv + b * CTXL, n, CTXL, cw[ch], cw[1536 + ch], cw[3072 + ch], cb[ch]);
    for (int o = 0; o < 2; ++o) {
        if (F.tid < 256) hfl[n] = HFC[(size_t)(o * 1024 + ch) * CTXL + n]; else hbl[n] = HFC[(size_t)(o * 1024 + 512 + ch) * CTXL + n];
        __syncthreads();
        float y = 0.f;
        for (int mI = 0; mI < CTXL; ++mI) { const int d = n - mI; y += zb[b * 256 + mI] * (d >= 0 ? hfl[d] : hbl[CTXL + d]); }
        y += p_hb[o * HYW] * zb[b * 256 + n];
        const GAS float* hx = o == 0 ? hx1 : hx2; const int xo = o == 0 ? 512 : 1024;
        const float r = conv3(hx + b * CTXL, n, CTXL, cw[xo + ch], cw[1536 + xo + ch], cw[3072 + xo + ch], cb[xo + ch]) * y;
        __syncthreads();
        if (o == 0) zb[b * 256 + n] = r; else hv[b * CTXL + n] = r;
        __syncthreads();
    }
}
__device__ __forceinline__ void fourier_ctx(Frame& F, int item, LAS float* S) {
    GAS float* T32 = WSP(float, WS_T32);
    const int b = item >> 7, gq = (item >> 5) & 3, m0 = (item & 31) * 2;
    LAS float* cs = S; LAS float* re = S + 256; LAS float* im = S + 256 + 512;
    __syncthreads();
    if (F.tid < 256) cs[F.tid] = cospif((float)F.tid * (1.0f / 128.0f));
    { const int mm = F.tid >> 8, n = F.tid & 255;
      re[F.tid] = T32[(size_t)(gq * 128 + m0 + mm) * MT + ML + b * CTXL + n]; im[F.tid] = T32[(size_t)(gq * 128 + 64 + m0 + mm) * MT + ML + b * CTXL + n]; }
    __syncthreads();
    const int k = F.tid & 255, mm = F.tid >> 8, m = m0 + mm;
    const float sc = 5.5242717280199031e-3f;
    float cr = 0.f, ci = 0.f, sr = 0.f, si = 0.f;
#pragma unroll 4
    for (int n = 0; n < 256; ++n) { const int ix = (k * n) & 255; const float c = cs[ix], sn = cs[(ix - 64) & 255]; const float a = re[mm * 256 + n], bq = im[mm * 256 + n];
        cr += a * c; ci += bq * c; sr += a * sn; si += bq * sn; }
    float oa, ob;
    if (m != 0) { oa = cr + si; ob = cr - si; } else { oa = cr; ob = ci; }
    T32[(size_t)(gq * 128 + m) * MT + ML + b * CTXL + k] = oa * sc; T32[(size_t)(gq * 128 + 64 + m) * MT + ML + b * CTXL + k] = ob * sc;
    __syncthreads();
}
__device__ __forceinline__ void fft_phase(Frame& F, int l, bool with_ctx) {
    LAS f32x2* X = (LAS f32x2*)F.lds;
    LAS f32x2* TH = (LAS f32x2*)(F.lds + TW_OFF); LAS f32x2* TL = TH + 128;
    if (F.tid < 256) { const int a = F.tid & 127; const float fr = F.tid < 128 ? (float)(128 * a) * (1.0f / 16384.0f) : (float)a * (1.0f / 16384.0f);
        float sn, cn; sincospif(fr, &sn, &cn); (F.tid < 128 ? TH : TL)[a] = (f32x2){cn, -sn}; }
    __syncthreads();
    for (int ch = F.vcu; ch < HYW; ch += F.G) hyena_latent(F, l, ch, X, TH, TL, WSP(f32x2, WS_KS) + (size_t)F.vcu * 2 * FFTN);
    for (int fu = F.vcu; fu < 512; fu += F.G) fourier_latent(F, fu >> 8, (fu >> 6) & 3, fu & 63, X, TH, TL);
    if (with_ctx) {
        LAS float* S = (LAS float*)F.lds;
        for (int ch = F.vcu; ch < HYW; ch += F.G) hyena_ctx(F, l, ch, S);
        for (int it = F.vcu; it < 256; it += F.G) fourier_ctx(F, it, S);
    }
}

__device__ __forceinline__ void merge_phase(Frame& F, int l, bool with_ctx) {
    const GAS bf16* A = WSP(bf16, WS_A); const GAS float* T32 = WSP(float, WS_T32); GAS bf16* H = WSP(bf16, WS_H);
    const GAS float* gain = IN(mix_norm_g) + (size_t)l * DM;
    LAS float* tile = (LAS float*)F.lds;
    const int TI = with_ctx ? 65 : 64;
    for (int it = F.vcu; it < 512; it += F.G) {
        const int tok0 = it * TI;
        for (int tk = F.wave; tk < TI; tk += NWAVES) {
            const size_t row = (size_t)(tok0 + tk);
            const v4u r0 = *(const GAS v4u*)(A + row * 1024 + 8 * F.lane), r1 = *(const GAS v4u*)(A + row * 1024 + 512 + 8 * F.lane);
            float v[16];
            v[0] = bf2f(r0.x & 0xffff); v[1] = bf2f(r0.x >> 16); v[2] = bf2f(r0.y & 0xffff); v[3] = bf2f(r0.y >> 16); v[4] = bf2f(r0.z & 0xffff); v[5] = bf2f(r0.z >> 16); v[6] = bf2f(r0.w & 0xffff); v[7] = bf2f(r0.w >> 16);
            v[8] = bf2f(r1.x & 0xffff); v[9] = bf2f(r1.x >> 16); v[10] = bf2f(r1.y & 0xffff); v[11] = bf2f(r1.y >> 16); v[12] = bf2f(r1.z & 0xffff); v[13] = bf2f(r1.z >> 16); v[14] = bf2f(r1.w & 0xffff); v[15] = bf2f(r1.w >> 16);
            float ss = 0.f;
#pragma unroll
            for (int j = 0; j < 16; ++j) ss += v[j] * v[j];
            const float rstd = 1.0f / sqrtf(wave_sum(ss, F.lane) * (1.0f / NAW) + EPS);
            const f32x4 g0 = *(const GAS f32x4*)(gain + 8 * F.lane), g1 = *(const GAS f32x4*)(gain + 8 * F.lane + 4), g2 = *(const GAS f32x4*)(gain + 512 + 8 * F.lane), g3 = *(const GAS f32x4*)(gain + 512 + 8 * F.lane + 4);
            v4u o0, o1;
            o0.x = pk2(v[0] * rstd * g0.x, v[1] * rstd * g0.y); o0.y = pk2(v[2] * rstd * g0.z, v[3] * rstd * g0.w); o0.z = pk2(v[4] * rstd * g1.x, v[5] * rstd * g1.y); o0.w = pk2(v[6] * rstd * g1.z, v[7] * rstd * g1.w);
            o1.x = pk2(v[8] * rstd * g2.x, v[9] * rstd * g2.y); o1.y = pk2(v[10] * rstd * g2.z, v[11] * rstd * g2.w); o1.z = pk2(v[12] * rstd * g3.x, v[13] * rstd * g3.y); o1.w = pk2(v[14] * rstd * g3.z, v[15] * rstd * g3.w);
            *(GAS v4u*)(H + row * DM + 8 * F.lane) = o0; *(GAS v4u*)(H + row * DM + 512 + 8 * F.lane) = o1;
        }
        for (int grp = 0; grp < 2; ++grp) {
            __syncthreads();
            for (int c8 = F.wave * 64; c8 < F.wave * 64 + 64; c8 += 8) {
                float v[8], w[8];
#pragma unroll
                for (int u = 0; u < 8; ++u) { const GAS float* src = T32 + (size_t)(grp * 512 + c8 + u) * MT + tok0; v[u] = src[F.lane]; w[u] = (TI > 64 && F.lane == 0) ? src[64] : 0.f; }
#pragma unroll
                for (int u = 0; u < 8; ++u) { tile[(c8 + u) * 65 + F.lane] = v[u]; if (TI > 64 && F.lane == 0) tile[(c8 + u) * 65 + 64] = w[u]; }
            }
            __syncthreads();
            for (int tk = F.wave; tk < TI; tk += NWAVES) {
                float vv[8]; float ss = 0.f;
#pragma unroll
                for (int i = 0; i < 8; ++i) { const int chn = F.lane + 64 * i; int srow = chn;
                    if (grp == 0) { const int cc = chn & 127; srow = (chn & ~127) + (cc <= 64 ? cc : 192 - cc); }
                    vv[i] = tile[srow * 65 + tk]; ss += vv[i] * vv[i]; }
                const float rstd = 1.0f / sqrtf(wave_sum(ss, F.lane) * (1.0f / 512.0f) + EPS);
                GAS bf16* hp = H + (size_t)(tok0 + tk) * DM + NAW + grp * 512;
#pragma unroll
                for (int i = 0; i < 8; ++i) { const int chn = F.lane + 64 * i; hp[chn] = (bf16)f2bf(vv[i] * rstd * gain[NAW + grp * 512 + chn]); }
            }
        }
    }
}

#define REFRESH(F) do { int t_ = threadIdx.x; asm volatile("" : "+v"(t_)); F.tid = t_; F.lane = t_ & 63; F.wave = __builtin_amdgcn_readfirstlane(t_ >> 6); \
    GAS unsigned char* w_ = args.ws; asm volatile("" : "+s"(w_)); F.ws = w_; GAS float* o_ = args.out; asm volatile("" : "+s"(o_)); F.out = o_; } while (0)
#ifndef REP_P1
#define REP_P1 1
#endif
#ifndef REP_P6
#define REP_P6 1
#endif
#ifndef REP_ATT
#define REP_ATT 1
#endif
#ifndef REP_PA
#define REP_PA 1
#endif
#ifndef REP_THIN
#define REP_THIN 1
#endif
__device__ __forceinline__ int opaque_int(int v) { asm volatile("" : "+s"(v)); return v; }
__global__ void __launch_bounds__(NTHR, 2) fwd_kernel(Args args) {
    extern __shared__ __attribute__((aligned(16))) unsigned char lds[];
    Frame F;
    F.lds = (LAS unsigned char*)lds;
    F.tid = threadIdx.x; F.lane = F.tid & 63; F.wave = __builtin_amdgcn_readfirstlane(F.tid >> 6);
    F.G = gridDim.x; { const int bx = blockIdx.x; F.vcu = (F.G % 8 == 0) ? (bx % 8) * (F.G / 8) + bx / 8 : bx; }
    F.ws = args.ws; F.out = args.out;
    volatile LAS unsigned* MISC = (volatile LAS unsigned*)(F.lds + MISC_OFF);
    for (int u = F.tid; u < 64; u += NTHR) MISC[u] = 0u;
    __syncthreads();
    XcdBarrier bar = xcd_barrier_post((unsigned*)(F.ws + WS_CTL) + CW_BAR, MISC + 8);
    LAS unsigned char* ring = F.lds;
#define GRID_BAR() do { unsigned* bp_ = bar.bar; unsigned bx_ = bar.x; asm volatile("" : "+s"(bp_), "+s"(bx_)); XcdBarrier b_ = bar; b_.bar = bp_; b_.x = bx_; xcd_barrier(b_); } while (0)


#if !defined(OFF_PA)
    for (int rep = 0, nrep = opaque_int(REP_PA); rep < nrep; ++rep) { REFRESH(F); pa_adaln(F); __syncthreads(); pa_weights(F); __syncthreads(); pa_ctx_copy(F); }
#endif

    GRID_BAR();

    for (int l = 0; l < DEPTH; ++l) {
        const bool uc = l < DEPTH - 1;
        const int npm = uc ? PMT : PML;
        const GAS float* MODL = WSP(float, WS_MOD) + (size_t)l * 3 * (NMOD * DM);

#if !defined(OFF_P0)
        for (int rep = 0, nrep = opaque_int(REP_THIN); rep < nrep; ++rep) { REFRESH(F); norm_phase(F, l, 0, true, l > 0 ? 4 : 0); __syncthreads();
 REFRESH(F); filter_phase(F, l, uc); __syncthreads(); }
#endif

        GRID_BAR();
        {
            const char* Hb = (const char*)WSP(bf16, WS_H); const char* Wb = (const char*)(WSP(bf16, WS_WIN) + (size_t)l * DIN * DM);
            pg8::Sched2 S; S.n1 = PMT * 8; S.nM1 = PMT; S.nN1 = 8; S.n2 = 12 * PMT; S.nM2 = 12; S.nN2 = PMT; S.G = F.G; S.c = (int)blockIdx.x;
            S.A1 = Hb; S.B1 = Wb; S.A2 = Wb + (size_t)2048 * DM * 2; S.B2 = Hb; S.tstep = (size_t)256 * DM * 2;
            EpiIn E{WSP(bf16, WS_QK), WSP(bf16, WS_VT), WSP(float, WS_T32)};

#if !defined(OFF_P1)
            for (int rep = 0, nrep = opaque_int(REP_P1); rep < nrep; ++rep) { pg8::gemm_phase<EpiIn, pg8::Sched2, true, true>(ring, DM, DM, S, E); __syncthreads(); }
#endif

        }
        GRID_BAR();

#if !defined(OFF_ATT)
        for (int rep = 0, nrep = opaque_int(REP_ATT); rep < nrep; ++rep) { REFRESH(F); attn_phase(F, l, uc); }
#endif
#if !defined(OFF_FFT)
        REFRESH(F); fft_phase(F, l, uc);
#endif

        GRID_BAR();

#if !defined(OFF_P3)
        for (int rep = 0, nrep = opaque_int(REP_THIN); rep < nrep; ++rep) { REFRESH(F); merge_phase(F, l, uc); __syncthreads(); }
#endif

        GRID_BAR();
        {
            pg8::Sched2 S; S.n1 = PML * 8; S.nM1 = PML; S.nN1 = 8; S.n2 = 0; S.nM2 = 1; S.nN2 = 1; S.G = F.G; S.c = (int)blockIdx.x;
            S.A1 = (const char*)WSP(bf16, WS_H); S.B1 = (const char*)(WSP(bf16, WS_WOUT) + (size_t)l * DM * DM); S.A2 = S.A1; S.B2 = S.B1; S.tstep = (size_t)256 * DM * 2;
            EpiRes E{l == 0 ? IN(x) : F.out, WSP(float, WS_XC), F.out, WSP(float, WS_XC), MODL + 2 * DM};
#if !defined(OFF_P4)
            pg8::gemm_phase<EpiRes, pg8::Sched2, true, true>(ring, DM, DM, S, E);
#endif
            if (uc) {
                __syncthreads();
                pg8::SchedK SK; SK.nsub = 16 * 4; SK.nN = 8; SK.ksplit = 4; SK.pm0 = PML; SK.G = F.G; SK.c = (int)blockIdx.x; SK.A = S.A1; SK.B = S.B1; SK.tstep = S.tstep; SK.kbytes = 512 * 2;
                EpiSlab EA{WSP(float, WS_SLAB), MODL + 2 * DM};
#if !defined(OFF_P4)
                pg8::gemm_phase<EpiSlab, pg8::SchedK, true, true>(ring, DM, 512, SK, EA);
#endif
            }
        }
        GRID_BAR();

#if !defined(OFF_P5)
        for (int rep = 0, nrep = opaque_int(REP_THIN); rep < nrep; ++rep) { REFRESH(F); norm_phase(F, l, 1, uc, 4); }
#endif

        GRID_BAR();
        {
            pg8::Sched2 S; S.n1 = npm * 44; S.nM1 = npm; S.nN1 = 44; S.n2 = 0; S.nM2 = 1; S.nN2 = 1; S.G = F.G; S.c = (int)blockIdx.x;
            S.A1 = (const char*)WSP(bf16, WS_H); S.B1 = (const char*)(WSP(bf16, WS_WUP) + (size_t)l * 2 * DFF * DM); S.A2 = S.A1; S.B2 = S.B1; S.tstep = (size_t)256 * DM * 2;
            GAS float* EG = WSP(float, WS_EDGE);
            EpiUp E{WSP(bf16, WS_HID), EG, EG + EDGE_ELEMS, EG + 2 * EDGE_ELEMS, IN(ffn_conv_w) + (size_t)l * 3 * DFF, IN(ffn_conv_b) + (size_t)l * DFF};

#if !defined(OFF_P6)
            for (int rep = 0, nrep = opaque_int(REP_P6); rep < nrep; ++rep) { pg8::gemm_phase<EpiUp, pg8::Sched2, true, true>(ring, DM, DM, S, E); __syncthreads(); }
#endif

        }
        GRID_BAR();

#if !defined(OFF_P6B)
        for (int rep = 0, nrep = opaque_int(REP_THIN); rep < nrep; ++rep) { REFRESH(F); edge_fix_phase(F, l, uc); }
#endif

        GRID_BAR();
        {
            pg8::Sched2 S; S.n1 = PML * 8; S.nM1 = PML; S.nN1 = 8; S.n2 = 0; S.nM2 = 1; S.nN2 = 1; S.G = F.G; S.c = (int)blockIdx.x;
            S.A1 = (const char*)WSP(bf16, WS_HID); S.B1 = (const char*)(WSP(bf16, WS_WDN) + (size_t)l * DM * DFF); S.A2 = S.A1; S.B2 = S.B1; S.tstep = (size_t)256 * DFF * 2;
            EpiRes E{F.out, WSP(float, WS_XC), F.out, WSP(float, WS_XC), MODL + 5 * DM};
#if !defined(OFF_P7)
            pg8::gemm_phase<EpiRes, pg8::Sched2, true, true>(ring, DFF, DFF, S, E);
#endif
            if (uc) {
                __syncthreads();
                pg8::SchedK SK; SK.nsub = 16 * 4; SK.nN = 8; SK.ksplit = 4; SK.pm0 = PML; SK.G = F.G; SK.c = (int)blockIdx.x; SK.A = S.A1; SK.B = S.B1; SK.tstep = S.tstep; SK.kbytes = 1408 * 2;
                EpiSlab EA{WSP(float, WS_SLAB), MODL + 5 * DM};
#if !defined(OFF_P7)
                pg8::gemm_phase<EpiSlab, pg8::SchedK, true, true>(ring, DFF, 1408, SK, EA);
#endif
            }
        }
        GRID_BAR();
    }
    REFRESH(F); final_norm_phase(F);
}

extern "C" void kernel_launch(void* const* d_in, const int* in_sizes, int n_in, void* d_out, int out_size, void* d_ws, size_t ws_size, hipStream_t stream) {
    static int grid = 0;
    if (grid == 0) {
        if (n_in != 26 || in_sizes[0] != ML * DM || out_size != ML * DM || ws_size < WS_END) { fprintf(stderr, "kernel_launch: unexpected shapes (n_in %d, in0 %d, out %d, ws %zu < %zu)\n", n_in, n_in > 0 ? in_sizes[0] : -1, out_size, ws_size, (size_t)WS_END); grid = -1; return; }
        int dev = 0, cus = 0, per_cu = 0;
        if (hipGetDevice(&dev) != hipSuccess || hipDeviceGetAttribute(&cus, hipDeviceAttributeMultiprocessorCount, dev) != hipSuccess) { grid = -1; return; }
        if (hipFuncSetAttribute((const void*)fwd_kernel, hipFuncAttributeMaxDynamicSharedMemorySize, LDS_BYTES) != hipSuccess) { fprintf(stderr, "kernel_launch: hipFuncSetAttribute failed\n"); grid = -1; return; }
        if (hipOccupancyMaxActiveBlocksPerMultiprocessor(&per_cu, (const void*)fwd_kernel, NTHR, LDS_BYTES) != hipSuccess || per_cu < 1) { fprintf(stderr, "kernel_launch: occupancy query reports %d\n", per_cu); }
        (void)hipGetLastError();
        grid = cus;
    }
    if (grid < 0) return;
    if (hipMemsetAsync((char*)d_ws + WS_CTL, 0, CTL_ZERO_BYTES, stream) != hipSuccess) return;
    Args a{};
    for (int i = 0; i < 26; ++i) a.in[i] = (const GAS float*)d_in[i];
    a.out = (GAS float*)d_out; a.ws = (GAS unsigned char*)d_ws;
    hipLaunchKernelGGL(fwd_kernel, dim3(grid), dim3(NTHR), LDS_BYTES, stream, a);
}
```

Baseline: 17.28 ms.

## Pair attention query rows per K/V load and fold radix-4 FFT pass into pointwise multiply

Attention now handles two adjacent query rows per wave, so each loaded K/V neighbourhood row feeds both queries and shared context keys are loaded once. The Hyena convolution keeps the whole filter spectrum in registers and fuses the last forward radix-4 pass, the spectral multiply and the first inverse radix-4 pass, removing global spill traffic and extra LDS sweeps. The stride-4 pass16 is split into two sequential sub-butterflies to lower register pressure. Probe scaffolding and split repetition counters are also added but stay disabled by default. Pairing queries raises register use, which may cut occupancy.

```diff
diff --git a/kernel.hip b/kernel.hip
--- a/kernel.hip
+++ b/kernel.hip
@@ -236,6 +236,7 @@
     for (int o = 1; o < 64; o <<= 1) v += lane_read(v, lane ^ o);
     return v;
 }
+__device__ __forceinline__ int opaque_int(int v) { asm volatile("" : "+s"(v)); return v; }
 __device__ __forceinline__ float gelu_tanh(float x) {
     const float t = x * (1.0f + 0.044715f * x * x) * (-2.302208198f);
     const float e = __builtin_amdgcn_exp2f(t);
@@ -556,9 +557,9 @@
         }
     }
 };
-struct EpiRes {
+template <bool DRY = false> struct EpiResT {
     static constexpr bool PERM = false, AFTER_DRAIN = false;
-    const GAS float* base_l; const GAS float* base_c; GAS float* out_l; GAS float* out_c; const GAS float* gate;
+    const GAS float* base_l; const GAS float* base_c; GAS float* out_l; GAS float* out_c; const GAS float* gate; int never;
     __device__ __forceinline__ void operator()(pg8::f32x4 (&acc)[2][2][4][2], const pg8::Unit& u, int wr_, int wc_, int fr_, int fq_) const {
         int t_ = threadIdx.x; asm volatile("" : "+v"(t_));
         const int fr = t_ & 15, fq = (t_ >> 4) & 3, wc = (t_ >> 6) & 3, wr = t_ >> 8; (void)wr_; (void)wc_; (void)fr_; (void)fq_;
@@ -579,7 +580,7 @@
                 for (int bj = 0; bj < 2; ++bj)
 #pragma unroll
                     for (int n = 0; n < 2; ++n) { const pg8::f32x4 b = *(const GAS pg8::f32x4*)(bs + off + bj * 128 + n * 16);
-                        *(GAS pg8::f32x4*)(os + off + bj * 128 + n * 16) = b + gv[bj][n] * acc[ai][bj][m][n]; }
+                        if (!DRY || never) *(GAS pg8::f32x4*)(os + off + bj * 128 + n * 16) = b + gv[bj][n] * acc[ai][bj][m][n]; }
                 asm volatile("" ::: "memory"); }
     }
 };
@@ -606,6 +607,7 @@
                     for (int n = 0; n < 2; ++n) *(GAS pg8::f32x4*)(os + bj * 128 + n * 16) = gv[bj][n] * acc[ai][bj][m][n]; }
     }
 };
+typedef EpiResT<false> EpiRes;
 struct EpiUp {
     static constexpr bool PERM = true, AFTER_DRAIN = false;
     GAS bf16* HID; GAS float* EG; GAS float* EP; GAS float* EU; const GAS float* cw; const GAS float* cb;
@@ -760,6 +762,39 @@
 #pragma unroll
     for (int dt = 0; dt < 8; ++dt) { v2u w; w.x = pg8::cvt_pk_bf16(o[dt][0] * inv, o[dt][1] * inv); w.y = pg8::cvt_pk_bf16(o[dt][2] * inv, o[dt][3] * inv); *(GAS v2u*)(ap + 16 * dt) = w; }
 }
+__device__ __forceinline__ void attn_pair(Frame& F, int b, int h, int r, int c0, const LAS float* bias_h) {
+    const GAS bf16* QK = WSP(bf16, WS_QK); const GAS bf16* VT = WSP(bf16, WS_VT); GAS bf16* A = WSP(bf16, WS_A);
+    const int q = F.lane & 15, g = F.lane >> 4;
+    const int qrowA = b * SEQ + r * GRIDW + c0, qrowB = qrowA + GRIDW;
+    bf16x8 qfA[4], qfB[4];
+    { const GAS bf16* qp = QK + (size_t)(qrowA + q) * 2048 + h * 128 + 8 * g;
+#pragma unroll
+      for (int dc = 0; dc < 4; ++dc) { qfA[dc] = *(const GAS bf16x8*)(qp + 32 * dc); qfB[dc] = *(const GAS bf16x8*)(qp + (size_t)GRIDW * 2048 + 32 * dc); } }
+    f32x4 oA[8], oB[8];
+#pragma unroll
+    for (int dt = 0; dt < 8; ++dt) { oA[dt] = (f32x4){0.f, 0.f, 0.f, 0.f}; oB[dt] = oA[dt]; }
+    float mA = -1e30f, lA = 0.f, mB = -1e30f, lB = 0.f;
+    const int r0A = min(max(r - 4, 0), GROWS - 8), r0B = min(max(r - 3, 0), GROWS - 8), kc0 = min(max(c0 - 8, 0), 32), cq = c0 + q, cs = min(max(cq - 8, 0), 48);
+    const GAS bf16* kh = QK + 1024 + h * 128; const GAS bf16* vh = VT + (size_t)(h * 128) * MT;
+    AttnK KK; AttnV VV;
+    for (int kr = r0A; kr < r0B + 8; ++kr) {
+        const int tok = b * SEQ + kr * GRIDW + kc0;
+        attn_load_k(KK, kh + (size_t)tok * 2048, q, g); attn_load_v(VV, vh + tok, q, g);
+        if (kr < r0A + 8) attn_compute(KK, VV, qfA, oA, mA, lA, F.lane, g, true, kc0, cs, bias_h + (kr - r + 7) * 31, cq);
+        if (kr >= r0B)    attn_compute(KK, VV, qfB, oB, mB, lB, F.lane, g, true, kc0, cs, bias_h + (kr - r + 6) * 31, cq);
+    }
+    for (int cc = 0; cc < 8; ++cc) {
+        attn_load_k_ctx(KK, F.lds + ATT_KC_OFF, cc, q, g); attn_load_v_ctx(VV, F.lds + ATT_VC_OFF, cc, q, g);
+        attn_compute(KK, VV, qfA, oA, mA, lA, F.lane, g, false, 0, 0, bias_h, 0);
+        attn_compute(KK, VV, qfB, oB, mB, lB, F.lane, g, false, 0, 0, bias_h, 0);
+    }
+    lA += lane_read(lA, F.lane ^ 16); lA += lane_read(lA, F.lane ^ 32); lB += lane_read(lB, F.lane ^ 16); lB += lane_read(lB, F.lane ^ 32);
+    const float iA = 1.0f / lA, iB = 1.0f / lB;
+    GAS bf16* ap = A + (size_t)(qrowA + q) * 1024 + h * 128 + 4 * g;
+#pragma unroll
+    for (int dt = 0; dt < 8; ++dt) { v2u w; w.x = pg8::cvt_pk_bf16(oA[dt][0] * iA, oA[dt][1] * iA); w.y = pg8::cvt_pk_bf16(oA[dt][2] * iA, oA[dt][3] * iA); *(GAS v2u*)(ap + 16 * dt) = w;
+        v2u x; x.x = pg8::cvt_pk_bf16(oB[dt][0] * iB, oB[dt][1] * iB); x.y = pg8::cvt_pk_bf16(oB[dt][2] * iB, oB[dt][3] * iB); *(GAS v2u*)(ap + (size_t)GRIDW * 1024 + 16 * dt) = x; }
+}
 __device__ __forceinline__ void attn_phase(Frame& F, int l, bool with_ctx) {
     LAS float* bias = (LAS float*)(F.lds + ATT_BIAS_OFF);
     const GAS float* p_rpb = IN(na_rpb) + (size_t)l * NHEAD * 465;
@@ -776,7 +811,11 @@
             *(LAS v4u*)(F.lds + ATT_VC_OFF + row * ATT_VC_PITCH + pc * 16) = *(const GAS v4u*)(VT + (size_t)(h * 128 + row) * MT + ML + b * CTXL + 8 * pc); }
         __syncthreads();
         const int rb = sub * 2 + (F.wave >> 2), c0 = 16 * (F.wave & 3);
+#if defined(ATT_SINGLE)
         for (int rr = 0; rr < 8; ++rr) { const int r = rb * 8 + rr; attn_tile(F, true, b, h, r, c0, b * SEQ + r * GRIDW + c0, bias + h * 465); }
+#else
+        for (int rr = 0; rr < 8; rr += 2) attn_pair(F, b, h, rb * 8 + rr, c0, bias + h * 465);
+#endif
         if (with_ctx) {
             if ((F.wave & 3) == 0) { const int t = sub; if ((F.wave >> 2) == (t & 1)) attn_tile(F, false, b, h, 0, 0, ML + b * CTXL + 16 * t, bias + h * 465); }
         }
@@ -825,15 +864,18 @@
         for (int d = 0; d < 4; ++d) X[base + (c + 4 * d) * stride] = x[4 * c + d];
 }
 template <bool INV> __device__ __forceinline__ void pass16_s4(LAS f32x2* X, const LAS f32x2* TH, const LAS f32x2* TL, int blk, int h) {
-    LAS f32x4* P = (LAS f32x4*)(X + blk * 68 + 2 * h);
-    f32x2 xa[16], xb[16];
-#pragma unroll
-    for (int q = 0; q < 16; ++q) { const f32x4 v = P[2 * q]; xa[q] = (f32x2){v.x, v.y}; xb[q] = (f32x2){v.z, v.w}; }
-    bfly16<INV>(xa, TH, TL, (2 * h) * 512); bfly16<INV>(xb, TH, TL, (2 * h + 1) * 512);
-#pragma unroll
-    for (int c = 0; c < 4; ++c)
-#pragma unroll
-        for (int d = 0; d < 4; ++d) P[2 * (c + 4 * d)] = (f32x4){xa[4 * c + d].x, xa[4 * c + d].y, xb[4 * c + d].x, xb[4 * c + d].y};
+#pragma unroll 1
+    for (int s = 0; s < 2; ++s) {
+        LAS f32x2* P = X + blk * 68 + 2 * h + s;
+        f32x2 x[16];
+#pragma unroll
+        for (int q = 0; q < 16; ++q) x[q] = P[4 * q];
+        bfly16<INV>(x, TH, TL, (2 * h + s) * 512);
+#pragma unroll
+        for (int c = 0; c < 4; ++c)
+#pragma unroll
+            for (int d = 0; d < 4; ++d) P[4 * (c + 4 * d)] = x[4 * c + d];
+    }
 }
 template <bool INV> __device__ __forceinline__ void pass4_s1(LAS f32x2* X, int b) {
     LAS f32x4* P = (LAS f32x4*)(X + 4 * b + ((b >> 4) << 2));
@@ -842,7 +884,7 @@
     r4<INV>(x0, x1, x2, x3);
     P[0] = (f32x4){x0.x, x0.y, x1.x, x1.y}; P[1] = (f32x4){x2.x, x2.y, x3.x, x3.y};
 }
-__device__ __forceinline__ void fft_fwd(LAS f32x2* X, const LAS f32x2* TH, const LAS f32x2* TL, int tid) {
+__device__ __forceinline__ void fft_fwd_head(LAS f32x2* X, const LAS f32x2* TH, const LAS f32x2* TL, int tid) {
 #pragma unroll 1
     for (int i = 0; i < 2; ++i) { const int j = tid + NTHR * i; pass16<false>(X, TH, TL, j + ((j >> 6) << 2), 1088, 2 * j); }
     __syncthreads();
@@ -851,22 +893,28 @@
     __syncthreads();
     pass16_s4<false>(X, TH, TL, tid >> 1, tid & 1);
     __syncthreads();
+}
+__device__ __forceinline__ void fft_fwd(LAS f32x2* X, const LAS f32x2* TH, const LAS f32x2* TL, int tid) {
+    fft_fwd_head(X, TH, TL, tid);
 #pragma unroll 2
     for (int i = 0; i < 8; ++i) pass4_s1<false>(X, tid + NTHR * i);
+    __syncthreads();
+}
+__device__ __forceinline__ void fft_inv_tail(LAS f32x2* X, const LAS f32x2* TH, const LAS f32x2* TL, int tid) {
+    pass16_s4<true>(X, TH, TL, tid >> 1, tid & 1);
+    __syncthreads();
+#pragma unroll 1
+    for (int i = 0; i < 2; ++i) { const int b = tid + NTHR * i, j = b & 63, blk = b >> 6; pass16<true>(X, TH, TL, blk * 1088 + j, 68, 32 * j); }
+    __syncthreads();
+#pragma unroll 1
+    for (int i = 0; i < 2; ++i) { const int j = tid + NTHR * i; pass16<true>(X, TH, TL, j + ((j >> 6) << 2), 1088, 2 * j); }
     __syncthreads();
 }
 __device__ __forceinline__ void fft_inv(LAS f32x2* X, const LAS f32x2* TH, const LAS f32x2* TL, int tid) {
 #pragma unroll 2
     for (int i = 0; i < 8; ++i) pass4_s1<true>(X, tid + NTHR * i);
     __syncthreads();
-    pass16_s4<true>(X, TH, TL, tid >> 1, tid & 1);
-    __syncthreads();
-#pragma unroll 1
-    for (int i = 0; i < 2; ++i) { const int b = tid + NTHR * i, j = b & 63, blk = b >> 6; pass16<true>(X, TH, TL, blk * 1088 + j, 68, 32 * j); }
-    __syncthreads();
-#pragma unroll 1
-    for (int i = 0; i < 2; ++i) { const int j = tid + NTHR * i; pass16<true>(X, TH, TL, j + ((j >> 6) << 2), 1088, 2 * j); }
-    __syncthreads();
+    fft_inv_tail(X, TH, TL, tid);
 }
 __device__ __forceinline__ int freq_pos(int k) { return phys(((k & 15) << 10) | (((k >> 4) & 15) << 6) | (((k >> 8) & 15) << 2) | (k >> 12)); }
 
@@ -883,15 +931,14 @@
 }
 
 #define LT() ({ int lt_ = tid; asm volatile("" : "+v"(lt_)); lt_; })
-__device__ __forceinline__ void hyena_latent(Frame& F, int l, int ch, LAS f32x2* X, const LAS f32x2* TH, const LAS f32x2* TL, GAS f32x2* KS) {
+__device__ __forceinline__ void hyena_latent(Frame& F, int l, int ch, LAS f32x2* X, const LAS f32x2* TH, const LAS f32x2* TL, GAS f32x2* KS, bool wr = true) {
     GAS float* T32 = WSP(float, WS_T32);
     GAS float* hv = T32 + (size_t)(512 + ch) * MT; const GAS float* hx1 = T32 + (size_t)(1024 + ch) * MT; const GAS float* hx2 = T32 + (size_t)(1536 + ch) * MT;
     const GAS float* cw = IN(hy_conv_w) + (size_t)l * 3 * 1536; const GAS float* cb = IN(hy_conv_b) + (size_t)l * 1536;
     const GAS float* HF = WSP(float, WS_HF); const GAS float* p_hb = IN(hy_bias) + (size_t)l * 2 * HYW + ch;
     const int tid = F.tid;
-    constexpr int KR = 6;
-    GAS f32x4* KS4 = (GAS f32x4*)KS; GAS f32x4* KE4 = KS4 + FFTN / 2;
-    f32x4 kreg[2 * KR];
+    GAS f32x4* KE4 = (GAS f32x4*)KS;
+    f32x4 kreg[16];
     for (int o = 0; o < 2; ++o) {
         const GAS float* hf = HF + (size_t)(o * 1024 + ch) * SEQ; const GAS float* hbr = HF + (size_t)(o * 1024 + 512 + ch) * SEQ;
         const float bias = p_hb[o * HYW];
@@ -899,6 +946,9 @@
         const GAS float* hx = o == 0 ? hx1 : hx2; const int xo = o == 0 ? 512 : 1024;
         const float xw0 = cw[xo + ch], xw1 = cw[1536 + xo + ch], xw2 = cw[3072 + xo + ch], xbb = cb[xo + ch];
         for (int par = 0; par < 2; ++par) {
+#if defined(PROBE_ELEM)
+            for (int rep_ = 0; rep_ < 2; ++rep_)
+#endif
 #pragma unroll
             for (int i = 0; i < 8; ++i) { const int g = LT() + NTHR * i, n0 = 4 * g; const f32x4 f = *(const GAS f32x4*)(hf + n0), bk = *(const GAS f32x4*)(hbr + n0);
                 LAS f32x4* XP = (LAS f32x4*)(X + phys(n0));
@@ -906,10 +956,15 @@
                 else { f32x2 w[4]; tw4(TH, TL, n0, w); const f32x4 d = f - bk;
                     XP[0] = (f32x4){w[0].x * d.x, w[0].y * d.x, w[1].x * d.y, w[1].y * d.y}; XP[1] = (f32x4){w[2].x * d.z, w[2].y * d.z, w[3].x * d.w, w[3].y * d.w}; } }
             __syncthreads();
-            fft_fwd(X, TH, TL, tid);
-#pragma unroll
-            for (int i = 0; i < 8; ++i) { const int g = LT() + NTHR * i; const LAS f32x4* XP = (const LAS f32x4*)(X + phys(4 * g)); if (i < KR) { kreg[2 * i] = XP[0]; kreg[2 * i + 1] = XP[1]; } else { KS4[2 * g] = XP[0]; KS4[2 * g + 1] = XP[1]; } }
+            fft_fwd_head(X, TH, TL, tid);
+#pragma unroll
+            for (int i = 0; i < 8; ++i) { const int b = LT() + NTHR * i; const LAS f32x4* P = (const LAS f32x4*)(X + 4 * b + ((b >> 4) << 2)); const f32x4 u = P[0], v = P[1];
+                f32x2 x0 = {u.x, u.y}, x1 = {u.z, u.w}, x2 = {v.x, v.y}, x3 = {v.z, v.w}; r4<false>(x0, x1, x2, x3);
+                kreg[2 * i] = (f32x4){x0.x, x0.y, x1.x, x1.y}; kreg[2 * i + 1] = (f32x4){x2.x, x2.y, x3.x, x3.y}; }
             __syncthreads();
+#if defined(PROBE_ELEM)
+            for (int rep_ = 0; rep_ < 2; ++rep_)
+#endif
 #pragma unroll 2
             for (int i = 0; i < 8; ++i) { const int g = LT() + NTHR * i, n0 = 4 * g;
                 f32x4 z0, z1; if (o == 0) { z0 = conv3v(hv, n0, SEQ, vw0, vw1, vw2, vbb); z1 = conv3v(hv + SEQ, n0, SEQ, vw0, vw1, vw2, vbb); } else { z0 = *(const GAS f32x4*)(hv + n0); z1 = *(const GAS f32x4*)(hv + SEQ + n0); }
@@ -924,14 +979,16 @@
             for (int i = 0; i < 8; ++i) { const int g = LT() + NTHR * i; LAS f32x4* XP = (LAS f32x4*)(X + phys(4 * g)); XP[0] = XP[0] * (1.0f / 16384.0f); XP[1] = XP[1] * (1.0f / 16384.0f); }
             __syncthreads();
 #endif
-            fft_fwd(X, TH, TL, tid);
-#pragma unroll
-            for (int i = 0; i < 8; ++i) { const int g = LT() + NTHR * i; LAS f32x4* XP = (LAS f32x4*)(X + phys(4 * g)); f32x4 k0, k1; if (i < KR) { k0 = kreg[2 * i]; k1 = kreg[2 * i + 1]; } else { k0 = KS4[2 * g]; k1 = KS4[2 * g + 1]; } const f32x4 u0 = XP[0], u1 = XP[1];
-                const f32x2 a0 = cmul((f32x2){u0.x, u0.y}, (f32x2){k0.x, k0.y}), a1 = cmul((f32x2){u0.z, u0.w}, (f32x2){k0.z, k0.w}), a2 = cmul((f32x2){u1.x, u1.y}, (f32x2){k1.x, k1.y}), a3 = cmul((f32x2){u1.z, u1.w}, (f32x2){k1.z, k1.w});
-                XP[0] = (f32x4){a0.x, a0.y, a1.x, a1.y}; XP[1] = (f32x4){a2.x, a2.y, a3.x, a3.y};
+            fft_fwd_head(X, TH, TL, tid);
+#pragma unroll
+            for (int i = 0; i < 8; ++i) { const int b = LT() + NTHR * i; LAS f32x4* P = (LAS f32x4*)(X + 4 * b + ((b >> 4) << 2)); const f32x4 u = P[0], v = P[1], k0 = kreg[2 * i], k1 = kreg[2 * i + 1];
+                f32x2 x0 = {u.x, u.y}, x1 = {u.z, u.w}, x2 = {v.x, v.y}, x3 = {v.z, v.w}; r4<false>(x0, x1, x2, x3);
+                x0 = cmul(x0, (f32x2){k0.x, k0.y}); x1 = cmul(x1, (f32x2){k0.z, k0.w}); x2 = cmul(x2, (f32x2){k1.x, k1.y}); x3 = cmul(x3, (f32x2){k1.z, k1.w});
+                r4<true>(x0, x1, x2, x3);
+                P[0] = (f32x4){x0.x, x0.y, x1.x, x1.y}; P[1] = (f32x4){x2.x, x2.y, x3.x, x3.y};
                 if (i & 1) asm volatile("" ::: "memory"); }
             __syncthreads();
-            fft_inv(X, TH, TL, tid);
+            fft_inv_tail(X, TH, TL, tid);
             if (par == 0) {
 #pragma unroll
                 for (int i = 0; i < 8; ++i) { const int g = LT() + NTHR * i; const LAS f32x4* XP = (const LAS f32x4*)(X + phys(4 * g)); KE4[2 * g] = XP[0]; KE4[2 * g + 1] = XP[1]; }
@@ -953,11 +1010,11 @@
             XP[1] = (f32x4){g1.x * y0.y, g1.y * y1.y, g1.z * y2.y, g1.w * y3.y}; }
         __syncthreads();
 #pragma unroll
-        for (int i = 0; i < 8; ++i) { const int g = LT() + NTHR * i, n0 = 4 * g; const LAS f32x4* XP = (const LAS f32x4*)(X + phys(n0)); *(GAS f32x4*)(hv + n0) = XP[0]; *(GAS f32x4*)(hv + SEQ + n0) = XP[1]; }
+        for (int i = 0; i < 8; ++i) { const int g = LT() + NTHR * i, n0 = 4 * g; const LAS f32x4* XP = (const LAS f32x4*)(X + phys(n0)); if (wr) { *(GAS f32x4*)(hv + n0) = XP[0]; *(GAS f32x4*)(hv + SEQ + n0) = XP[1]; } }
         __syncthreads();
     }
 }
-__device__ __forceinline__ void fourier_latent(Frame& F, int b, int gq, int m, LAS f32x2* X, const LAS f32x2* TH, const LAS f32x2* TL) {
+__device__ __forceinline__ void fourier_latent(Frame& F, int b, int gq, int m, LAS f32x2* X, const LAS f32x2* TH, const LAS f32x2* TL, bool wr = true) {
     GAS float* T32 = WSP(float, WS_T32);
     GAS float* ra = T32 + (size_t)(gq * 128 + m) * MT + b * SEQ; GAS float* rb = T32 + (size_t)(gq * 128 + 64 + m) * MT + b * SEQ;
     const int tid = F.tid;
@@ -972,10 +1029,10 @@
 #pragma unroll
         for (int e = 0; e < 4; ++e) { const int k = k0 + e; const f32x2 u = X[freq_pos(k)], v = X[freq_pos((FFTN - k) & (FFTN - 1))];
             if (m != 0) { oa[e] = u.x * sc; ob[e] = v.x * sc; } else { oa[e] = (u.x + v.x) * (0.5f * sc); ob[e] = (u.y + v.y) * (0.5f * sc); } }
-        *(GAS f32x4*)(ra + k0) = oa; *(GAS f32x4*)(rb + k0) = ob; }
-    __syncthreads();
-}
-__device__ __forceinline__ void hyena_ctx(Frame& F, int l, int ch, LAS float* S) {
+        if (wr) { *(GAS f32x4*)(ra + k0) = oa; *(GAS f32x4*)(rb + k0) = ob; } }
+    __syncthreads();
+}
+__device__ __forceinline__ void hyena_ctx(Frame& F, int l, int ch, LAS float* S, bool wr = true) {
     GAS float* T32 = WSP(float, WS_T32);
     GAS float* hv = T32 + (size_t)(512 + ch) * MT + ML; const GAS float* hx1 = T32 + (size_t)(1024 + ch) * MT + ML; const GAS float* hx2 = T32 + (size_t)(1536 + ch) * MT + ML;
     const GAS float* cw = IN(hy_conv_w) + (size_t)l * 3 * 1536; const GAS float* cb = IN(hy_conv_b) + (size_t)l * 1536;
@@ -993,11 +1050,11 @@
         const GAS float* hx = o == 0 ? hx1 : hx2; const int xo = o == 0 ? 512 : 1024;
         const float r = conv3(hx + b * CTXL, n, CTXL, cw[xo + ch], cw[1536 + xo + ch], cw[3072 + xo + ch], cb[xo + ch]) * y;
         __syncthreads();
-        if (o == 0) zb[b * 256 + n] = r; else hv[b * CTXL + n] = r;
+        if (o == 0) zb[b * 256 + n] = r; else if (wr) hv[b * CTXL + n] = r;
         __syncthreads();
     }
 }
-__device__ __forceinline__ void fourier_ctx(Frame& F, int item, LAS float* S) {
+__device__ __forceinline__ void fourier_ctx(Frame& F, int item, LAS float* S, bool wr = true) {
     GAS float* T32 = WSP(float, WS_T32);
     const int b = item >> 7, gq = (item >> 5) & 3, m0 = (item & 31) * 2;
     LAS float* cs = S; LAS float* re = S + 256; LAS float* im = S + 256 + 512;
@@ -1014,7 +1071,7 @@
         cr += a * c; ci += bq * c; sr += a * sn; si += bq * sn; }
     float oa, ob;
     if (m != 0) { oa = cr + si; ob = cr - si; } else { oa = cr; ob = ci; }
-    T32[(size_t)(gq * 128 + m) * MT + ML + b * CTXL + k] = oa * sc; T32[(size_t)(gq * 128 + 64 + m) * MT + ML + b * CTXL + k] = ob * sc;
+    if (wr) { T32[(size_t)(gq * 128 + m) * MT + ML + b * CTXL + k] = oa * sc; T32[(size_t)(gq * 128 + 64 + m) * MT + ML + b * CTXL + k] = ob * sc; }
     __syncthreads();
 }
 __device__ __forceinline__ void fft_phase(Frame& F, int l, bool with_ctx) {
@@ -1023,10 +1080,19 @@
     if (F.tid < 256) { const int a = F.tid & 127; const float fr = F.tid < 128 ? (float)(128 * a) * (1.0f / 16384.0f) : (float)a * (1.0f / 16384.0f);
         float sn, cn; sincospif(fr, &sn, &cn); (F.tid < 128 ? TH : TL)[a] = (f32x2){cn, -sn}; }
     __syncthreads();
+#if defined(PROBE_HYENA)
+    { const bool wr0 = opaque_int(0) != 0; for (int ch = F.vcu; ch < HYW; ch += F.G) hyena_latent(F, l, ch, X, TH, TL, WSP(f32x2, WS_KS) + (size_t)F.vcu * 2 * FFTN, wr0); }
+#endif
     for (int ch = F.vcu; ch < HYW; ch += F.G) hyena_latent(F, l, ch, X, TH, TL, WSP(f32x2, WS_KS) + (size_t)F.vcu * 2 * FFTN);
+#if defined(PROBE_FOUR)
+    { const bool wr0 = opaque_int(0) != 0; for (int fu = F.vcu; fu < 512; fu += F.G) fourier_latent(F, fu >> 8, (fu >> 6) & 3, fu & 63, X, TH, TL, wr0); }
+#endif
     for (int fu = F.vcu; fu < 512; fu += F.G) fourier_latent(F, fu >> 8, (fu >> 6) & 3, fu & 63, X, TH, TL);
     if (with_ctx) {
         LAS float* S = (LAS float*)F.lds;
+#if defined(PROBE_CTX)
+        { const bool wr0 = opaque_int(0) != 0; for (int ch = F.vcu; ch < HYW; ch += F.G) hyena_ctx(F, l, ch, S, wr0); for (int it = F.vcu; it < 256; it += F.G) fourier_ctx(F, it, S, wr0); }
+#endif
         for (int ch = F.vcu; ch < HYW; ch += F.G) hyena_ctx(F, l, ch, S);
         for (int it = F.vcu; it < 256; it += F.G) fourier_ctx(F, it, S);
     }
@@ -1094,10 +1160,18 @@
 #ifndef REP_PA
 #define REP_PA 1
 #endif
-#ifndef REP_THIN
-#define REP_THIN 1
-#endif
-__device__ __forceinline__ int opaque_int(int v) { asm volatile("" : "+s"(v)); return v; }
+#ifndef REP_NORM
+#define REP_NORM 1
+#endif
+#ifndef REP_FILT
+#define REP_FILT 1
+#endif
+#ifndef REP_MERGE
+#define REP_MERGE 1
+#endif
+#ifndef REP_EDGE
+#define REP_EDGE 1
+#endif
 __global__ void __launch_bounds__(NTHR, 2) fwd_kernel(Args args) {
     extern __shared__ __attribute__((aligned(16))) unsigned char lds[];
     Frame F;
@@ -1125,8 +1199,8 @@
         const GAS float* MODL = WSP(float, WS_MOD) + (size_t)l * 3 * (NMOD * DM);
 
 #if !defined(OFF_P0)
-        for (int rep = 0, nrep = opaque_int(REP_THIN); rep < nrep; ++rep) { REFRESH(F); norm_phase(F, l, 0, true, l > 0 ? 4 : 0); __syncthreads();
- REFRESH(F); filter_phase(F, l, uc); __syncthreads(); }
+        for (int rep = 0, nrep = opaque_int(REP_NORM); rep < nrep; ++rep) { REFRESH(F); norm_phase(F, l, 0, true, (l > 0 && rep == 0) ? 4 : 0); __syncthreads(); }
+        for (int rep = 0, nrep = opaque_int(REP_FILT); rep < nrep; ++rep) { REFRESH(F); filter_phase(F, l, uc); __syncthreads(); }
 #endif
 
         GRID_BAR();
@@ -1153,14 +1227,17 @@
         GRID_BAR();
 
 #if !defined(OFF_P3)
-        for (int rep = 0, nrep = opaque_int(REP_THIN); rep < nrep; ++rep) { REFRESH(F); merge_phase(F, l, uc); __syncthreads(); }
+        for (int rep = 0, nrep = opaque_int(REP_MERGE); rep < nrep; ++rep) { REFRESH(F); merge_phase(F, l, uc); __syncthreads(); }
 #endif
 
         GRID_BAR();
         {
             pg8::Sched2 S; S.n1 = PML * 8; S.nM1 = PML; S.nN1 = 8; S.n2 = 0; S.nM2 = 1; S.nN2 = 1; S.G = F.G; S.c = (int)blockIdx.x;
             S.A1 = (const char*)WSP(bf16, WS_H); S.B1 = (const char*)(WSP(bf16, WS_WOUT) + (size_t)l * DM * DM); S.A2 = S.A1; S.B2 = S.B1; S.tstep = (size_t)256 * DM * 2;
-            EpiRes E{l == 0 ? IN(x) : F.out, WSP(float, WS_XC), F.out, WSP(float, WS_XC), MODL + 2 * DM};
+            EpiRes E{l == 0 ? IN(x) : F.out, WSP(float, WS_XC), F.out, WSP(float, WS_XC), MODL + 2 * DM, 0};
+#if defined(PROBE_P4)
+            { EpiResT<true> E0{E.base_l, E.base_c, E.out_l, E.out_c, E.gate, opaque_int(0)}; pg8::gemm_phase<EpiResT<true>, pg8::Sched2, true, true>(ring, DM, DM, S, E0); __syncthreads(); }
+#endif
 #if !defined(OFF_P4)
             pg8::gemm_phase<EpiRes, pg8::Sched2, true, true>(ring, DM, DM, S, E);
 #endif
@@ -1176,7 +1253,7 @@
         GRID_BAR();
 
 #if !defined(OFF_P5)
-        for (int rep = 0, nrep = opaque_int(REP_THIN); rep < nrep; ++rep) { REFRESH(F); norm_phase(F, l, 1, uc, 4); }
+        for (int rep = 0, nrep = opaque_int(REP_NORM); rep < nrep; ++rep) { REFRESH(F); norm_phase(F, l, 1, uc, rep == 0 ? 4 : 0); }
 #endif
 
         GRID_BAR();
@@ -1194,14 +1271,17 @@
         GRID_BAR();
 
 #if !defined(OFF_P6B)
-        for (int rep = 0, nrep = opaque_int(REP_THIN); rep < nrep; ++rep) { REFRESH(F); edge_fix_phase(F, l, uc); }
+        for (int rep = 0, nrep = opaque_int(REP_EDGE); rep < nrep; ++rep) { REFRESH(F); edge_fix_phase(F, l, uc); }
 #endif
 
         GRID_BAR();
         {
             pg8::Sched2 S; S.n1 = PML * 8; S.nM1 = PML; S.nN1 = 8; S.n2 = 0; S.nM2 = 1; S.nN2 = 1; S.G = F.G; S.c = (int)blockIdx.x;
             S.A1 = (const char*)WSP(bf16, WS_HID); S.B1 = (const char*)(WSP(bf16, WS_WDN) + (size_t)l * DM * DFF); S.A2 = S.A1; S.B2 = S.B1; S.tstep = (size_t)256 * DFF * 2;
-            EpiRes E{F.out, WSP(float, WS_XC), F.out, WSP(float, WS_XC), MODL + 5 * DM};
+            EpiRes E{F.out, WSP(float, WS_XC), F.out, WSP(float, WS_XC), MODL + 5 * DM, 0};
+#if defined(PROBE_P7)
+            { EpiResT<true> E0{E.base_l, E.base_c, E.out_l, E.out_c, E.gate, opaque_int(0)}; pg8::gemm_phase<EpiResT<true>, pg8::Sched2, true, true>(ring, DFF, DFF, S, E0); __syncthreads(); }
+#endif
 #if !defined(OFF_P7)
             pg8::gemm_phase<EpiRes, pg8::Sched2, true, true>(ring, DFF, DFF, S, E);
 #endif
```

Measured after the change: 16.75 ms. 1.03x faster.
